# Performance work log

Hardware: AMD Instinct MI355X
Metric: run time of the kernel (lower is better)

Reference implementation:

```python
"""Two layers of a hybrid causal decoder trunk with parallel gated token mixers.

Input  x: (BATCH, SEQ, D_MODEL) float32 residual stream (no embedding layer).
Output  : (BATCH, SEQ, D_MODEL) after DEPTH layers and a final RMSNorm.

N_META learned meta tokens are prepended and form their own leading chunk. They
are left-padded with masked slots so the chunk boundaries of the real frames do
not move. The meta tokens are dropped from the output.

Each layer has four sub-layers in order:
  1. x += 1/2 * SwiGLU(RMSNorm(x))
  2. x += Mixer(RMSNorm(x))
  3. x += 1/2 * SwiGLU(RMSNorm(x))
Mixer: one combined input projection is split column-wise among four parallel
branches:
  A  forgetting attention (FoX)
  B  multi-head latent attention with a decoupled rotary key
  C  chunked gated DeltaNet with a short causal conv
  D  RG-LRU with a width-4 causal conv
Each branch is projected to D_MODEL and scaled by its own per-channel sigmoid
gate computed from the normalised input. The gated branches are summed and
passed through one output projection.
"""
import math
import jax, jax.numpy as jnp
from jax import lax

D_MODEL = 1024
BATCH = 16
SEQ = 4096
DEPTH = 2

N_META = 16
BLOCK = 128
PAD_LEN = BLOCK - N_META
EPS = 1e-6
NEG_INF = -1e30

N_BRANCH = 4
D_BRANCH = 256

FOX_HEADS = 4
FOX_DH = 64

MLA_HEADS = 4
MLA_NOPE = 64
MLA_ROPE = 32
MLA_DV = 64
MLA_Q_RANK = 192
MLA_KV_RANK = 128
ROPE_BASE = 10000.0

GDN_HEADS = 4
GDN_DK = 64
GDN_DV = 64
GDN_CONV = 4
GDN_CHUNK = 64

LRU_WIDTH = 256
LRU_BLOCKS = 4
LRU_CONV = 4
LRU_C = 8.0

D_FF = 2816

OFF_FOX_QKV = 0
OFF_FOX_F = OFF_FOX_QKV + 3 * FOX_HEADS * FOX_DH
OFF_MLA_CQ = OFF_FOX_F + FOX_HEADS
OFF_MLA_CKV = OFF_MLA_CQ + MLA_Q_RANK
OFF_MLA_KR = OFF_MLA_CKV + MLA_KV_RANK
OFF_GDN_QKV = OFF_MLA_KR + MLA_ROPE
OFF_GDN_A = OFF_GDN_QKV + GDN_HEADS * (2 * GDN_DK + GDN_DV)
OFF_GDN_B = OFF_GDN_A + GDN_HEADS
OFF_GDN_G = OFF_GDN_B + GDN_HEADS
OFF_LRU = OFF_GDN_G + GDN_HEADS * GDN_DV
N_IN = OFF_LRU + LRU_WIDTH


def rmsnorm(x, g):
    xf = x.astype(jnp.float32)
    y = xf * lax.rsqrt(jnp.mean(xf * xf, axis=-1, keepdims=True) + EPS)
    return y.astype(x.dtype) * g


def l2norm(x):
    return x * lax.rsqrt(jnp.sum(x * x, axis=-1, keepdims=True) + EPS)


def swiglu(h, wi, wo):
    gu = h @ wi
    g, u = jnp.split(gu, 2, axis=-1)
    return (jax.nn.silu(g) * u) @ wo


def causal_dwconv(x, w):
    K, C = w.shape
    return lax.conv_general_dilated(
        x, w[:, None, :].astype(x.dtype), window_strides=(1,), padding=[(K - 1, 0)],
        dimension_numbers=('NWC', 'WIO', 'NWC'), feature_group_count=C)


def rope(x, cos, sin):
    half = x.shape[-1] // 2
    x1, x2 = x[..., :half], x[..., half:]
    return jnp.concatenate([x1 * cos - x2 * sin, x2 * cos + x1 * sin], axis=-1)


def blocked_causal_attention(q, k, v, scale, cum=None):
    """Causal softmax attention swept over BLOCK-query blocks.
    q, k: (B, H, T, dk); v: (B, H, T, dv).
    cum: optional (B, H, T) float32 cumulative log forget gate; logit[t, s] += cum[t] - cum[s].
    Key slots before PAD_LEN are masked."""
    B, H, T, dk = q.shape
    nb = T // BLOCK
    kpos = jnp.arange(T)
    key_ok = kpos >= PAD_LEN
    q_blocks = jnp.moveaxis(q.reshape(B, H, nb, BLOCK, dk), 2, 0)
    xs = (jnp.arange(nb), q_blocks)
    if cum is not None:
        xs = xs + (jnp.moveaxis(cum.reshape(B, H, nb, BLOCK), 2, 0),)

    def one_block(blk):
        i, q_i = blk[0], blk[1]
        s = jnp.einsum('bhqd,bhkd->bhqk', q_i, k, preferred_element_type=jnp.float32) * scale
        if cum is not None:
            s = s + blk[2][..., :, None] - cum[:, :, None, :]
        qpos = i * BLOCK + jnp.arange(BLOCK)
        mask = (kpos[None, :] <= qpos[:, None]) & key_ok[None, :]
        s = jnp.where(mask, s, NEG_INF)
        prob = jax.nn.softmax(s, axis=-1)
        return jnp.einsum('bhqk,bhkd->bhqd', prob.astype(v.dtype), v)

    out = lax.map(one_block, xs)
    return jnp.moveaxis(out, 0, 2).reshape(B, H, T, v.shape[-1])


def fox_branch(p, b_f):
    B, T, _ = p.shape
    qkv = p[..., OFF_FOX_QKV:OFF_FOX_F].reshape(B, T, 3, FOX_HEADS, FOX_DH)
    q = qkv[:, :, 0].transpose(0, 2, 1, 3)
    k = qkv[:, :, 1].transpose(0, 2, 1, 3)
    v = qkv[:, :, 2].transpose(0, 2, 1, 3)
    log_f = jax.nn.log_sigmoid((p[..., OFF_FOX_F:OFF_MLA_CQ] + b_f).astype(jnp.float32))
    cum = jnp.cumsum(log_f, axis=1).transpose(0, 2, 1)
    o = blocked_causal_attention(q, k, v, FOX_DH ** -0.5, cum)
    return o.transpose(0, 2, 1, 3).reshape(B, T, FOX_HEADS * FOX_DH)


def mla_branch(p, g_qn, w_q_up, g_kvn, w_kv_up, cos, sin):
    B, T, _ = p.shape
    cq = rmsnorm(p[..., OFF_MLA_CQ:OFF_MLA_CKV], g_qn)
    q = (cq @ w_q_up).reshape(B, T, MLA_HEADS, MLA_NOPE + MLA_ROPE)
    ckv = rmsnorm(p[..., OFF_MLA_CKV:OFF_MLA_KR], g_kvn)
    kv = (ckv @ w_kv_up).reshape(B, T, MLA_HEADS, MLA_NOPE + MLA_DV)
    k_rope = rope(p[..., OFF_MLA_KR:OFF_GDN_QKV], cos, sin)
    q_rope = rope(q[..., MLA_NOPE:], cos[:, None], sin[:, None])
    q = jnp.concatenate([q[..., :MLA_NOPE], q_rope], axis=-1)
    k = jnp.concatenate([kv[..., :MLA_NOPE],
                         jnp.broadcast_to(k_rope[:, :, None], (B, T, MLA_HEADS, MLA_ROPE))], axis=-1)
    v = kv[..., MLA_NOPE:]
    o = blocked_causal_attention(q.transpose(0, 2, 1, 3), k.transpose(0, 2, 1, 3),
                                 v.transpose(0, 2, 1, 3), (MLA_NOPE + MLA_ROPE) ** -0.5)
    return o.transpose(0, 2, 1, 3).reshape(B, T, MLA_HEADS * MLA_DV)


def gdn_branch(p, conv_w, a_log, dt_bias, g_on):
    B, T, _ = p.shape
    H, DK, DV, C = GDN_HEADS, GDN_DK, GDN_DV, GDN_CHUNK
    f32 = jnp.float32
    qkv = jax.nn.silu(causal_dwconv(p[..., OFF_GDN_QKV:OFF_GDN_A], conv_w)).astype(f32)
    q = l2norm(qkv[..., :H * DK].reshape(B, T, H, DK)) * DK ** -0.5
    k = l2norm(qkv[..., H * DK:2 * H * DK].reshape(B, T, H, DK))
    v = qkv[..., 2 * H * DK:].reshape(B, T, H, DV)
    beta = jax.nn.sigmoid(p[..., OFF_GDN_B:OFF_GDN_G].astype(f32))
    g = -jnp.exp(a_log.astype(f32)) * jax.nn.softplus(
        p[..., OFF_GDN_A:OFF_GDN_B].astype(f32) + dt_bias.astype(f32))
    nc = T // C

    def chunks(t):
        return jnp.moveaxis(t, 2, 1).reshape((B, H, nc, C) + t.shape[3:])

    q, k, v, beta, g = chunks(q), chunks(k), chunks(v), chunks(beta), chunks(g)
    G = jnp.cumsum(g, axis=-1)
    idx = jnp.arange(C)
    strict = idx[:, None] > idx[None, :]
    incl = idx[:, None] >= idx[None, :]
    decay = jnp.exp(jnp.where(incl, G[..., :, None] - G[..., None, :], NEG_INF))
    kb = k * beta[..., None]
    vb = v * beta[..., None]
    m = jnp.eye(C, dtype=f32) + jnp.where(
        strict, jnp.einsum('bhnik,bhnjk->bhnij', kb, k) * decay, 0.0)
    rhs = jnp.concatenate([kb * jnp.exp(G)[..., None], vb], axis=-1)
    sol = lax.linalg.triangular_solve(m, rhs, left_side=True, lower=True, unit_diagonal=True)
    w, u = sol[..., :DK], sol[..., DK:]
    qk = jnp.where(incl, jnp.einsum('bhnik,bhnjk->bhnij', q, k) * decay, 0.0)
    q_dec = q * jnp.exp(G)[..., None]
    k_dec = k * jnp.exp(G[..., -1:] - G)[..., None]
    g_last = jnp.exp(G[..., -1])
    xs = (jnp.moveaxis(q_dec, 2, 0), jnp.moveaxis(k_dec, 2, 0), jnp.moveaxis(w, 2, 0),
          jnp.moveaxis(u, 2, 0), jnp.moveaxis(qk, 2, 0), jnp.moveaxis(g_last, 2, 0))

    def step(S, inp):
        q_c, k_c, w_c, u_c, qk_c, gl_c = inp
        v_new = u_c - jnp.einsum('bhck,bhkv->bhcv', w_c, S)
        o_c = jnp.einsum('bhck,bhkv->bhcv', q_c, S) + jnp.einsum('bhij,bhjv->bhiv', qk_c, v_new)
        S = S * gl_c[..., None, None] + jnp.einsum('bhck,bhcv->bhkv', k_c, v_new)
        return S, o_c

    S0 = jnp.zeros((B, H, DK, DV), f32)
    _, o = lax.scan(step, S0, xs)
    o = jnp.moveaxis(o, 0, 2).reshape(B, H, T, DV).transpose(0, 2, 1, 3)
    gate = jax.nn.silu(p[..., OFF_GDN_G:OFF_LRU].astype(f32)).reshape(B, T, H, DV)
    o = rmsnorm(o, g_on) * gate
    return o.reshape(B, T, H * DV).astype(p.dtype)


def rglru_branch(p, valid, conv_w, conv_b, w_a, b_a, w_x, b_x, lam):
    B, T, _ = p.shape
    f32 = jnp.float32
    xr = causal_dwconv(p[..., OFF_LRU:N_IN], conv_w) + conv_b
    xr = jnp.where(valid[None, :, None], xr, 0)
    xb = xr.reshape(B, T, LRU_BLOCKS, LRU_WIDTH // LRU_BLOCKS)
    r = jax.nn.sigmoid(jnp.einsum('btni,nij->btnj', xb, w_a).reshape(B, T, LRU_WIDTH) + b_a).astype(f32)
    ig = jax.nn.sigmoid(jnp.einsum('btni,nij->btnj', xb, w_x).reshape(B, T, LRU_WIDTH) + b_x).astype(f32)
    log_a = -LRU_C * r * jax.nn.softplus(-lam.astype(f32))
    a = jnp.exp(log_a)
    b = jnp.sqrt(-jnp.expm1(2.0 * log_a)) * ig * xr.astype(f32)

    def combine(e1, e2):
        return (e1[0] * e2[0], e2[0] * e1[1] + e2[1])

    _, h = lax.associative_scan(combine, (a, b), axis=1)
    return h.astype(p.dtype)


def hybrid_mixer(u, valid, cos, sin, w_in, fox_bf, mla_gq, mla_wq, mla_gkv, mla_wkv,
                 gdn_conv, gdn_alog, gdn_dtb, gdn_gon, lru_conv, lru_conv_b, lru_wa, lru_ba,
                 lru_wx, lru_bx, lru_lam, w_gate, b_gate, w_branch, w_out):
    p = u @ w_in
    ys = (fox_branch(p, fox_bf),
          mla_branch(p, mla_gq, mla_wq, mla_gkv, mla_wkv, cos, sin),
          gdn_branch(p, gdn_conv, gdn_alog, gdn_dtb, gdn_gon),
          rglru_branch(p, valid, lru_conv, lru_conv_b, lru_wa, lru_ba, lru_wx, lru_bx, lru_lam))
    merged = jax.nn.sigmoid(u @ w_gate[0] + b_gate[0]) * (ys[0] @ w_branch[0])
    for n in range(1, N_BRANCH):
        merged = merged + jax.nn.sigmoid(u @ w_gate[n] + b_gate[n]) * (ys[n] @ w_branch[n])
    return merged @ w_out


def setup_inputs(seed: int = 0) -> dict:
    key = jax.random.key(seed)
    k = jax.random.split(key, 32)
    f32 = jnp.float32
    D, L, F = D_MODEL, DEPTH, D_FF

    def nrm(i, shape, scale):
        return scale * jax.random.normal(k[i], shape, f32)

    def gain(i, shape):
        return 1.0 + 0.02 * jax.random.normal(k[i], shape, f32)

    u_a = jax.random.uniform(k[22], (L, LRU_WIDTH), f32, 0.9, 0.999)
    a_base = u_a ** (1.0 / LRU_C)
    lru_lam = jnp.log(a_base) - jnp.log1p(-a_base)
    dt = jnp.exp(jax.random.uniform(k[14], (L, GDN_HEADS), f32, math.log(1e-3), math.log(1e-1)))
    gdn_dtb = dt + jnp.log(-jnp.expm1(-dt))
    gdn_alog = jnp.log(jax.random.uniform(k[13], (L, GDN_HEADS), f32, 1.0, 16.0))
    return {
        "x": nrm(0, (BATCH, SEQ, D), 1.0),
        "meta": nrm(1, (N_META, D), 1.0),
        "ln_ffn1": gain(2, (L, D)),
        "ffn1_wi": nrm(3, (L, D, 2 * F), D ** -0.5),
        "ffn1_wo": nrm(4, (L, F, D), F ** -0.5),
        "ln_mix": gain(5, (L, D)),
        "w_in": nrm(6, (L, D, N_IN), D ** -0.5),
        "fox_bf": 3.0 + nrm(7, (L, FOX_HEADS), 0.1),
        "mla_gq": gain(8, (L, MLA_Q_RANK)),
        "mla_wq": nrm(9, (L, MLA_Q_RANK, MLA_HEADS * (MLA_NOPE + MLA_ROPE)), MLA_Q_RANK ** -0.5),
        "mla_gkv": gain(10, (L, MLA_KV_RANK)),
        "mla_wkv": nrm(11, (L, MLA_KV_RANK, MLA_HEADS * (MLA_NOPE + MLA_DV)), MLA_KV_RANK ** -0.5),
        "gdn_conv": nrm(12, (L, GDN_CONV, GDN_HEADS * (2 * GDN_DK + GDN_DV)), GDN_CONV ** -0.5),
        "gdn_alog": gdn_alog,
        "gdn_dtb": gdn_dtb,
        "gdn_gon": gain(15, (L, GDN_DV)),
        "lru_conv": nrm(16, (L, LRU_CONV, LRU_WIDTH), LRU_CONV ** -0.5),
        "lru_conv_b": nrm(17, (L, LRU_WIDTH), 0.01),
        "lru_wa": nrm(18, (L, LRU_BLOCKS, LRU_WIDTH // LRU_BLOCKS, LRU_WIDTH // LRU_BLOCKS), (LRU_WIDTH // LRU_BLOCKS) ** -0.5),
        "lru_ba": nrm(19, (L, LRU_WIDTH), 0.01),
        "lru_wx": nrm(20, (L, LRU_BLOCKS, LRU_WIDTH // LRU_BLOCKS, LRU_WIDTH // LRU_BLOCKS), (LRU_WIDTH // LRU_BLOCKS) ** -0.5),
        "lru_bx": nrm(21, (L, LRU_WIDTH), 0.01),
        "lru_lam": lru_lam,
        "w_gate": nrm(23, (L, N_BRANCH, D, D), D ** -0.5),
        "b_gate": nrm(24, (L, N_BRANCH, D), 0.01),
        "w_branch": nrm(25, (L, N_BRANCH, D_BRANCH, D), D_BRANCH ** -0.5),
        "w_out": nrm(26, (L, D, D), D ** -0.5),
        "ln_ffn2": gain(27, (L, D)),
        "ffn2_wi": nrm(28, (L, D, 2 * F), D ** -0.5),
        "ffn2_wo": nrm(29, (L, F, D), F ** -0.5),
        "ln_final": gain(30, (D,)),
    }


def reference(x, meta, ln_ffn1, ffn1_wi, ffn1_wo, ln_mix, w_in, fox_bf, mla_gq, mla_wq,
              mla_gkv, mla_wkv, gdn_conv, gdn_alog, gdn_dtb, gdn_gon, lru_conv, lru_conv_b,
              lru_wa, lru_ba, lru_wx, lru_bx, lru_lam, w_gate, b_gate, w_branch, w_out,
              ln_ffn2, ffn2_wi, ffn2_wo, ln_final):
    B, S, D = x.shape
    T = BLOCK + S
    h = jnp.concatenate([jnp.zeros((B, PAD_LEN, D), x.dtype),
                         jnp.broadcast_to(meta.astype(x.dtype)[None], (B, N_META, D)), x], axis=1)
    pos = jnp.arange(T)
    valid = pos >= PAD_LEN
    rel = (pos - PAD_LEN).astype(jnp.float32)
    inv_freq = ROPE_BASE ** (-(jnp.arange(0, MLA_ROPE, 2, dtype=jnp.float32) / MLA_ROPE))
    ang = rel[:, None] * inv_freq[None, :]
    cos = jnp.cos(ang).astype(x.dtype)
    sin = jnp.sin(ang).astype(x.dtype)
    for l in range(DEPTH):
        h = h + 0.5 * swiglu(rmsnorm(h, ln_ffn1[l]), ffn1_wi[l], ffn1_wo[l])
        u = jnp.where(valid[None, :, None], rmsnorm(h, ln_mix[l]), 0)
        h = h + hybrid_mixer(u, valid, cos, sin, w_in[l], fox_bf[l], mla_gq[l], mla_wq[l],
                             mla_gkv[l], mla_wkv[l], gdn_conv[l], gdn_alog[l], gdn_dtb[l],
                             gdn_gon[l], lru_conv[l], lru_conv_b[l], lru_wa[l], lru_ba[l],
                             lru_wx[l], lru_bx[l], lru_lam[l], w_gate[l], b_gate[l],
                             w_branch[l], w_out[l])
        h = h + 0.5 * swiglu(rmsnorm(h, ln_ffn2[l]), ffn2_wi[l], ffn2_wo[l])
    y = rmsnorm(h, ln_final)
    return y[:, BLOCK:]
```

## Files before the change

kernel.hip:

```cpp
#include <hip/hip_runtime.h>
#include <hip/hip_cooperative_groups.h>
#include <cstdio>
#include <cstring>
namespace cg = cooperative_groups;

#ifndef REP_MASK
#define REP_MASK 0
#endif
#ifndef GK_MASK
#define GK_MASK 0xff
#endif
#ifndef EN_MASK
#define EN_MASK 0xff
#endif
#ifndef ONE_LAUNCH
#define ONE_LAUNCH 1
#endif

#define LAS __attribute__((address_space(3)))
typedef unsigned short bf16_t;
typedef short bf16x8 __attribute__((ext_vector_type(8)));
typedef float f32x4 __attribute__((ext_vector_type(4)));
typedef float f32x16 __attribute__((ext_vector_type(16)));
typedef unsigned u32x4 __attribute__((ext_vector_type(4)));
typedef unsigned u32x2 __attribute__((ext_vector_type(2)));

constexpr int NB = 16, TT = 4224, NT = NB * TT, DM = 1024, FF = 2816, PADL = 112, PN = 2560;
constexpr int HR = NT / 2;
constexpr float EPS = 1e-6f, LOG2E = 1.4426950408889634f;
constexpr int NTHR = 512, LDS_BYTES = 131072;
constexpr int PC_FQ = 0, PC_FK = 256, PC_FV = 512, PC_CQ = 768, PC_CKV = 960, PC_KR = 1088, PC_GQ = 1120, PC_GK = 1376, PC_GV = 1632,
              PC_GG = 1888, PC_LRU = 2144, PC_FF = 2400, PC_GA = 2404, PC_GB = 2408;
constexpr size_t W_WI1 = 0, W_WO1 = W_WI1 + 5632ull * 1024 * 2, W_WI2 = W_WO1 + 1024ull * 2816 * 2, W_WO2 = W_WI2 + 5632ull * 1024 * 2,
                 W_WIN = W_WO2 + 1024ull * 2816 * 2, W_WUP = W_WIN + 2560ull * 1024 * 2, W_WG = W_WUP + 1024ull * 384 * 2,
                 W_WB = W_WG + 4096ull * 1024 * 2, W_WOUT = W_WB + 4096ull * 256 * 2, W_LAYER = W_WOUT + 1024ull * 1024 * 2;
constexpr size_t OFF_H = 0, OFF_W = OFF_H + (size_t)NT * DM * 4, OFF_UN = OFF_W + 2 * W_LAYER, OFF_BIG = OFF_UN + (size_t)NT * DM * 2,
                 OFF_REST = OFF_BIG + (size_t)NT * FF * 2;
constexpr size_t OFF_AMLA = OFF_REST, OFF_QM = OFF_AMLA + (size_t)NT * 384 * 2, OFF_KM = OFF_QM + (size_t)NT * 384 * 2,
                 OFF_CUM = OFF_KM + (size_t)NT * 384 * 2, OFF_ROPE = OFF_CUM + (size_t)NB * 4 * TT * 4, WS_END = OFF_ROPE + (size_t)TT * 32 * 4;
constexpr size_t OFF_MERGED = OFF_REST;
static_assert(WS_END <= (1ull << 30), "workspace");
constexpr size_t OO_YS = 0, OO_VM = OO_YS + (size_t)NT * 1024 * 2, OO_GW = OO_VM + (size_t)NT * 256 * 2,
                 OO_GU = OO_GW + (size_t)NB * 4 * 66 * 4096 * 2, OO_END = OO_GU + (size_t)NB * 4 * 66 * 4096 * 2;
static_assert(OO_END <= (size_t)NB * 4096 * 1024 * 4, "out scratch");

struct KP { const float* in[31]; char* ws; char* out; int lo, hi;
    __device__ __forceinline__ const float* inp(int i) const { return in[i]; } };
typedef KP KPA;

__device__ __forceinline__ unsigned cvt_pk_bf16(float lo, float hi) { unsigned r; asm("v_cvt_pk_bf16_f32 %0, %1, %2" : "=v"(r) : "v"(lo), "v"(hi)); return r; }
__device__ __forceinline__ bf16_t f2bf(float f) { return (bf16_t)(cvt_pk_bf16(f, 0.f) & 0xffffu); }
__device__ __forceinline__ float bf2f(bf16_t b) { return __uint_as_float(((unsigned)b) << 16); }
__device__ __forceinline__ float bflo(unsigned w) { return __uint_as_float(w << 16); }
__device__ __forceinline__ float bfhi(unsigned w) { return __uint_as_float(w & 0xffff0000u); }
__device__ __forceinline__ float sigmoidf_(float x) { return __builtin_amdgcn_rcpf(1.0f + __expf(-x)); }
__device__ __forceinline__ float siluf_(float x) { return x * sigmoidf_(x); }
__device__ __forceinline__ int otid() { int t = threadIdx.x; asm volatile("" : "+v"(t)); return t; }
__device__ __forceinline__ int obid() { return (int)blockIdx.x; }
__device__ __forceinline__ int ogdim() { return (int)gridDim.x; }
__device__ __forceinline__ float wave_sum(float v) {
#pragma unroll
    for (int o = 32; o >= 1; o >>= 1) v += __shfl_xor(v, o);
    return v;
}

namespace pg8 {
constexpr int BM = 256, BK = 64, HALF = 128, HTB = HALF * BK * 2, NXCD = 8, WGM = 8;
__device__ __forceinline__ int lds_byte(int r, int c) { const int st = (r >> 4) * 2 + (c >> 5), rr = r & 15, cc = c & 31, ob = rr * 64 + cc * 2; return st * 1024 + (ob ^ (((ob >> 9) & 1) << 5)); }
__device__ __forceinline__ void stage_rc(int b, int& R, int& C) { const int st = b / 1024, sb = b % 1024, swz = sb ^ (((sb >> 9) & 1) << 5); R = (st >> 1) * 16 + swz / 64; C = (st & 1) * 32 + (swz % 64) / 2; }
__device__ __forceinline__ int perm32(int rho) { const int n = rho >> 4, i = rho & 15; return 8 * (i >> 2) + 4 * n + (i & 3); }

__device__ __forceinline__ const char* uptr(const char* p) { const unsigned long long v = (unsigned long long)p;
    const unsigned lo = __builtin_amdgcn_readfirstlane((unsigned)v), hi = __builtin_amdgcn_readfirstlane((unsigned)(v >> 32)); return (const char*)(((unsigned long long)hi << 32) | lo); }
struct Unit { int pm, pn; const char* pa; const char* pb; };
struct Sched {
    int nM, nN, nwg, G, c, mode; const char* A; const char* B; size_t tA, tB;
    __device__ void init(int nM_, int nN_, int G_, int c_, int mode_, const void* A_, int lda, const void* B_, int ldb) {
        nM = nM_; nN = nN_; nwg = nM * nN; G = G_; c = c_; mode = mode_; A = (const char*)A_; B = (const char*)B_; tA = (size_t)BM * lda * 2; tB = (size_t)BM * ldb * 2; }
    __device__ bool next(int i, Unit& u) const {
        const long L = (long)i * G + c; if (L >= nwg) return false;
        int wgid = (int)L; { const int q = nwg / NXCD, r = nwg % NXCD, xcd = wgid % NXCD, off = wgid / NXCD; wgid = (xcd < r ? xcd * (q + 1) : r * (q + 1) + (xcd - r) * q) + off; }
        const int nig = WGM * nN, gid = wgid / nig, fm = gid * WGM, gsz = (nM - fm) < WGM ? (nM - fm) : WGM;
        u.pm = fm + ((wgid % nig) % gsz); u.pn = (wgid % nig) / gsz;
        if (mode == 0) { u.pa = A + (size_t)u.pm * tA; u.pb = B + (size_t)u.pn * tB; }
        else { const int g = u.pn >> 2, q = u.pn & 3; u.pa = A + (size_t)u.pm * tA + (size_t)g * 512; u.pb = B + (size_t)g * (1024ull * 256 * 2) + (size_t)q * tB; }
        return true;
    }
};

template <class Epi>
__device__ __forceinline__ void gemm_phase(LAS unsigned char* lds, int K, int lda, int ldb, const Sched& S, const Epi& E) {
    const int tid = otid(), wid = __builtin_amdgcn_readfirstlane(tid >> 6), lane = tid & 63, wr = wid >> 2, wc = wid & 3, fr = lane & 15, fq = lane >> 4;
    const int nt = K / BK;
    unsigned voffA[2], voffB[2];
#pragma unroll
    for (int i = 0; i < 2; ++i) { int R, C; stage_rc(tid * 16 + i * 8192, R, C); const int Rb = Epi::PERM ? ((R & ~31) + perm32(R & 31)) : R;
        voffA[i] = (unsigned)(R * lda + C) * 2u; voffB[i] = (unsigned)(Rb * ldb + C) * 2u; }
    const size_t kstep = (size_t)(BK * 2);
    const size_t hA = (size_t)HALF * lda * 2, hB = (size_t)HALF * ldb * 2;
    const unsigned ldsw = (unsigned)wid * 1024u;
    const int aoff = lds_byte(wr * 64 + fr, fq * 8), boff = lds_byte(wc * 32 + fr, fq * 8);
#define PG8_SA(b, h) (((b) * 2 + (h)) * HTB)
#define PG8_SB(b, h) ((4 + (b) * 2 + (h)) * HTB)
#define PG8_STAGE(bufoff, gbase, voff) do { const char* _ub = (const char*)(gbase); _Pragma("unroll") for (int _i = 0; _i < 2; ++_i) { unsigned _vo = (voff)[_i]; asm volatile("" : "+v"(_vo)); \
        __builtin_amdgcn_global_load_lds((const unsigned*)(_ub + _vo), (LAS unsigned*)(lds + (bufoff) + ldsw + _i * 8192), 16, 0, 0); } } while (0)
#define PG8_LDA(dst, b, h) do { _Pragma("unroll") for (int m = 0; m < 4; ++m) _Pragma("unroll") for (int k = 0; k < 2; ++k) dst[m][k] = *(const LAS bf16x8*)(lds + PG8_SA(b, h) + aoff + m * 2048 + k * 1024); } while (0)
#define PG8_LDB(dst, b, h) do { _Pragma("unroll") for (int n = 0; n < 2; ++n) _Pragma("unroll") for (int k = 0; k < 2; ++k) dst[n][k] = *(const LAS bf16x8*)(lds + PG8_SB(b, h) + boff + n * 2048 + k * 1024); } while (0)
#define PG8_MMA(ai, bj, At, Bt) do { __builtin_amdgcn_s_setprio(1); _Pragma("unroll") for (int m = 0; m < 4; ++m) _Pragma("unroll") for (int n = 0; n < 2; ++n) _Pragma("unroll") for (int k = 0; k < 2; ++k) \
        acc[ai][bj][m][n] = __builtin_amdgcn_mfma_f32_16x16x32_bf16(Bt[n][k], At[m][k], acc[ai][bj][m][n], 0, 0, 0); __builtin_amdgcn_s_setprio(0); } while (0)
#define PG8_WAIT_V(n) asm volatile("s_waitcnt vmcnt(" #n ")" ::: "memory")
#define PG8_WAIT_L(n) asm volatile("s_waitcnt lgkmcnt(" #n ")" ::: "memory")
#define PG8_BAR __builtin_amdgcn_s_barrier()
#define PG8_SCHED __builtin_amdgcn_sched_barrier(0)
    Unit cur, nxt; int ui = 0;
    if (!S.next(0, cur)) return;
    f32x4 acc[2][2][4][2];
#pragma unroll
    for (int a = 0; a < 2; ++a)
#pragma unroll
        for (int b = 0; b < 2; ++b)
#pragma unroll
            for (int m = 0; m < 4; ++m)
#pragma unroll
                for (int n = 0; n < 2; ++n) acc[a][b][m][n] = (f32x4){0.f, 0.f, 0.f, 0.f};
    bf16x8 At[4][2], B0[2][2], B1[2][2];
    const char* cA = cur.pa; const char* cB = cur.pb;
    PG8_STAGE(PG8_SB(0, 0), cB, voffB); PG8_STAGE(PG8_SA(0, 0), cA, voffA); PG8_STAGE(PG8_SB(0, 1), cB + hB, voffB); PG8_STAGE(PG8_SA(0, 1), cA + hA, voffA);
    if (wr == 1) PG8_BAR;
    PG8_WAIT_V(4); PG8_BAR;
    PG8_STAGE(PG8_SB(1, 0), cB + kstep, voffB); PG8_STAGE(PG8_SA(1, 0), cA + kstep, voffA); PG8_STAGE(PG8_SB(1, 1), cB + hB + kstep, voffB);
    PG8_WAIT_V(6); PG8_BAR;
    for (;;) {
        const bool has_next = S.next(ui + 1, nxt);
        const char* nA = has_next ? nxt.pa : cA; const char* nB = has_next ? nxt.pb : cB;
        for (int t = 0; t < nt; t += 2) {
            const bool last = (t == nt - 2);
            const char* a1 = cA + (size_t)(t + 1) * kstep;
            const char* a2 = last ? nA : cA + (size_t)(t + 2) * kstep; const char* b2 = last ? nB : cB + (size_t)(t + 2) * kstep;
            const char* a3 = a2 + kstep; const char* b3 = b2 + kstep;
            PG8_LDB(B0, 0, 0); PG8_SCHED; PG8_LDA(At, 0, 0); PG8_STAGE(PG8_SA(1, 1), a1 + hA, voffA);
            PG8_WAIT_L(8); PG8_BAR; PG8_WAIT_L(0); PG8_MMA(0, 0, At, B0); PG8_BAR; PG8_SCHED;
            PG8_LDB(B1, 0, 1); PG8_STAGE(PG8_SB(0, 0), b2, voffB);
            PG8_BAR; PG8_WAIT_L(0); PG8_MMA(0, 1, At, B1); PG8_BAR;
            PG8_LDA(At, 0, 1); PG8_STAGE(PG8_SA(0, 0), a2, voffA);
            PG8_BAR; PG8_WAIT_L(0); PG8_MMA(1, 0, At, B0); PG8_BAR; PG8_SCHED;
            PG8_STAGE(PG8_SB(0, 1), b2 + hB, voffB);
            PG8_WAIT_V(6); PG8_BAR; PG8_MMA(1, 1, At, B1); PG8_BAR;
            PG8_LDB(B0, 1, 0); PG8_SCHED; PG8_LDA(At, 1, 0); PG8_STAGE(PG8_SA(0, 1), a2 + hA, voffA);
            PG8_WAIT_L(8); PG8_BAR; PG8_WAIT_L(0); PG8_MMA(0, 0, At, B0); PG8_BAR; PG8_SCHED;
            PG8_LDB(B1, 1, 1); PG8_STAGE(PG8_SB(1, 0), b3, voffB);
            PG8_BAR; PG8_WAIT_L(0); PG8_MMA(0, 1, At, B1); PG8_BAR;
            PG8_LDA(At, 1, 1); PG8_STAGE(PG8_SA(1, 0), a3, voffA);
            PG8_BAR; PG8_WAIT_L(0); PG8_MMA(1, 0, At, B0); PG8_BAR; PG8_SCHED;
            PG8_STAGE(PG8_SB(1, 1), b3 + hB, voffB);
            PG8_WAIT_V(6); PG8_BAR; PG8_MMA(1, 1, At, B1); PG8_BAR;
        }
        E(acc, cur, wr, wc, fr, fq);
        if (!has_next) break;
#pragma unroll
        for (int a = 0; a < 2; ++a)
#pragma unroll
            for (int b = 0; b < 2; ++b)
#pragma unroll
                for (int m = 0; m < 4; ++m)
#pragma unroll
                    for (int n = 0; n < 2; ++n) acc[a][b][m][n] = (f32x4){0.f, 0.f, 0.f, 0.f};
        cur = nxt; cA = nA; cB = nB; ++ui;
    }
    PG8_WAIT_V(0);
    if (wr == 0) PG8_BAR;
    PG8_BAR;
#undef PG8_SA
#undef PG8_SB
#undef PG8_STAGE
#undef PG8_LDA
#undef PG8_LDB
#undef PG8_MMA
#undef PG8_WAIT_V
#undef PG8_WAIT_L
#undef PG8_BAR
#undef PG8_SCHED
}

typedef f32x4 Acc[2][2][4][2];

struct EpiSwiglu {
    static constexpr bool PERM = true;
    bf16_t* O;
    __device__ __forceinline__ void operator()(const Acc& acc, const Unit& u, int wr, int wc, int fr, int fq) const {
        const int row0 = u.pm * BM + wr * 64 + fr, col0 = u.pn * 128 + wc * 32 + 8 * fq;
#pragma unroll
        for (int ai = 0; ai < 2; ++ai)
#pragma unroll
            for (int m = 0; m < 4; ++m) {
                const f32x4 g0 = acc[ai][0][m][0], g1 = acc[ai][0][m][1], u0 = acc[ai][1][m][0], u1 = acc[ai][1][m][1];
                u32x4 w;
                w.x = cvt_pk_bf16(siluf_(g0[0]) * u0[0], siluf_(g0[1]) * u0[1]); w.y = cvt_pk_bf16(siluf_(g0[2]) * u0[2], siluf_(g0[3]) * u0[3]);
                w.z = cvt_pk_bf16(siluf_(g1[0]) * u1[0], siluf_(g1[1]) * u1[1]); w.w = cvt_pk_bf16(siluf_(g1[2]) * u1[2], siluf_(g1[3]) * u1[3]);
                *(u32x4*)(O + (size_t)(row0 + ai * HALF + m * 16) * FF + col0) = w;
            }
    }
};
struct EpiResid {
    static constexpr bool PERM = false;
    float* H; float alpha;
    __device__ __forceinline__ void operator()(const Acc& acc, const Unit& u, int wr, int wc, int fr, int fq) const {
        const int row0 = u.pm * BM + wr * 64 + fr, col0 = u.pn * BM + wc * 32 + 4 * fq;
#pragma unroll
        for (int ai = 0; ai < 2; ++ai)
#pragma unroll
            for (int m = 0; m < 4; ++m) { float* rowp = H + (size_t)(row0 + ai * HALF + m * 16) * DM + col0;
#pragma unroll
                for (int bj = 0; bj < 2; ++bj)
#pragma unroll
                    for (int n = 0; n < 2; ++n) { f32x4 v = *(f32x4*)(rowp + bj * HALF + n * 16); v += acc[ai][bj][m][n] * alpha; *(f32x4*)(rowp + bj * HALF + n * 16) = v; } }
    }
};
struct EpiBf16 {
    static constexpr bool PERM = true;
    bf16_t* O; int ldc; int ymode;
    __device__ __forceinline__ void operator()(const Acc& acc, const Unit& u, int wr, int wc, int fr, int fq) const {
        const int row0 = u.pm * BM + wr * 64 + fr;
        bf16_t* base = O; int colt = u.pn * BM;
        if (ymode) { base += (size_t)(u.pn >> 2) * HR * 1024; colt = (u.pn & 3) * BM; }
        const int col0 = colt + wc * 32 + 8 * fq;
#pragma unroll
        for (int ai = 0; ai < 2; ++ai)
#pragma unroll
            for (int m = 0; m < 4; ++m) { bf16_t* rowp = base + (size_t)(row0 + ai * HALF + m * 16) * ldc + col0;
#pragma unroll
                for (int bj = 0; bj < 2; ++bj) { const f32x4 v0 = acc[ai][bj][m][0], v1 = acc[ai][bj][m][1];
                    u32x4 w; w.x = cvt_pk_bf16(v0[0], v0[1]); w.y = cvt_pk_bf16(v0[2], v0[3]); w.z = cvt_pk_bf16(v1[0], v1[1]); w.w = cvt_pk_bf16(v1[2], v1[3]);
                    *(u32x4*)(rowp + bj * HALF) = w; } }
    }
};
struct EpiMlaUp {
    static constexpr bool PERM = false;
    bf16_t* Qm; bf16_t* Km; bf16_t* Vm;
    __device__ __forceinline__ void operator()(const Acc& acc, const Unit& u, int wr, int wc, int fr, int fq) const {
        const int row0 = u.pm * BM + wr * 64 + fr;
#pragma unroll
        for (int bj = 0; bj < 2; ++bj) {
            const int g32 = u.pn * 8 + bj * 4 + wc;
            if (g32 >= 28) continue;
            if (g32 < 12) {
                {
#pragma unroll
                    for (int ai = 0; ai < 2; ++ai)
#pragma unroll
                        for (int m = 0; m < 4; ++m) { const size_t r = (size_t)(row0 + ai * HALF + m * 16);
#pragma unroll
                            for (int n = 0; n < 2; ++n) { const f32x4 v = acc[ai][bj][m][n]; u32x2 w; w.x = cvt_pk_bf16(v[0], v[1]); w.y = cvt_pk_bf16(v[2], v[3]);
                                *(u32x2*)(Qm + r * 384 + g32 * 32 + n * 16 + 4 * fq) = w; } }
                }
            } else {
                const int cc = (g32 - 12) * 32, hh = cc >> 7, w_ = cc & 127;
                bf16_t* dst; int ld;
                if (w_ < 64) { dst = Km + hh * 96 + w_; ld = 384; } else { dst = Vm + hh * 64 + (w_ - 64); ld = 256; }
#pragma unroll
                for (int ai = 0; ai < 2; ++ai)
#pragma unroll
                    for (int m = 0; m < 4; ++m) { const size_t r = (size_t)(row0 + ai * HALF + m * 16);
#pragma unroll
                        for (int n = 0; n < 2; ++n) { const f32x4 v = acc[ai][bj][m][n]; u32x2 w; w.x = cvt_pk_bf16(v[0], v[1]); w.y = cvt_pk_bf16(v[2], v[3]);
                            *(u32x2*)(dst + r * ld + n * 16 + 4 * fq) = w; } }
            }
        }
    }
};
struct EpiGate {
    static constexpr bool PERM = false;
    bf16_t* Mg; const bf16_t* Y; const float* bg; int rowoff;
    __device__ __forceinline__ void operator()(const Acc& acc, const Unit& u, int wr, int wc, int fr, int fq) const {
        const int row0 = u.pm * BM + wr * 64 + fr, colr = u.pn * 64 + wc * 16 + 4 * fq;
        f32x4 bv[4];
#pragma unroll
        for (int g = 0; g < 4; ++g) bv[g] = *(const f32x4*)(bg + g * 1024 + colr);
#pragma unroll
        for (int ai = 0; ai < 2; ++ai)
#pragma unroll
            for (int m = 0; m < 4; ++m) { const int rl = row0 + ai * HALF + m * 16;
                f32x4 s = (f32x4){0.f, 0.f, 0.f, 0.f};
#pragma unroll
                for (int bj = 0; bj < 2; ++bj)
#pragma unroll
                    for (int n = 0; n < 2; ++n) { const int g = 2 * bj + n; const f32x4 a = acc[ai][bj][m][n] + bv[g];
                        const u32x2 y = *(const u32x2*)(Y + ((size_t)g * HR + rl) * 1024 + colr);
                        s[0] += sigmoidf_(a[0]) * bflo(y.x); s[1] += sigmoidf_(a[1]) * bfhi(y.x); s[2] += sigmoidf_(a[2]) * bflo(y.y); s[3] += sigmoidf_(a[3]) * bfhi(y.y); }
                u32x2 w; w.x = cvt_pk_bf16(s[0], s[1]); w.y = cvt_pk_bf16(s[2], s[3]);
                *(u32x2*)(Mg + (size_t)(rowoff + rl) * 1024 + colr) = w; }
    }
};
}

__device__ __forceinline__ int win_map(int m) {
    if (m < 768) return m;
    if (m < 1888) return m + 4;
    if (m < 2400) return m + 12;
    if (m < 2404) return m - 1632;
    if (m < 2412) return m - 512;
    return -1;
}
template <int job>
__device__ __forceinline__ float wfetch(const KP& p, int l, int n, int k) {
    if constexpr (job == 0 || job == 2) { const int pn = n >> 8, bj = (n >> 7) & 1, c = n & 127; const float* s = (job == 0 ? p.inp(3) : p.inp(28)) + (size_t)l * 1024 * 5632; return s[(size_t)k * 5632 + bj * FF + pn * 128 + c]; }
    else if constexpr (job == 1 || job == 3) { const float* s = (job == 1 ? p.inp(4) : p.inp(29)) + (size_t)l * FF * 1024; return s[(size_t)k * 1024 + n]; }
    else if constexpr (job == 4) { const int o = win_map(n); return o < 0 ? 0.f : p.inp(6)[(size_t)l * 1024 * 2412 + (size_t)k * 2412 + o]; }
    else if constexpr (job == 5) { const int pn = n >> 8, bj = (n >> 7) & 1, wc = (n >> 5) & 3, nn = (n >> 4) & 1, fq = (n >> 2) & 3, j = n & 3; const int g = 2 * bj + nn, col = 64 * pn + 16 * wc + 4 * fq + j;
              return p.inp(23)[((size_t)(l * 4 + g) * 1024 + k) * 1024 + col]; }
    else if constexpr (job == 6) { const int g = n >> 10, col = n & 1023; return p.inp(25)[((size_t)(l * 4 + g) * 256 + k) * 1024 + col]; }
    else if constexpr (job == 7) return p.inp(26)[(size_t)l * 1024 * 1024 + (size_t)k * 1024 + n];
    else {
        if (n < 384) return k < 192 ? p.inp(9)[(size_t)l * 192 * 384 + (size_t)k * 384 + n] : 0.f;
        if (n < 896) return (k >= 192 && k < 320) ? p.inp(11)[(size_t)l * 128 * 512 + (size_t)(k - 192) * 512 + (n - 384)] : 0.f;
        return 0.f; }
}
template <int job>
__device__ __forceinline__ void prep_job(const KP& p, LAS unsigned char* lds, int rot) {
    constexpr int jNp[9] = {5632, 1024, 5632, 1024, 2560, 4096, 4096, 1024, 1024};
    constexpr int jKp[9] = {1024, 2816, 1024, 2816, 1024, 1024, 256, 1024, 384};
    constexpr size_t jOff[9] = {W_WI1, W_WO1, W_WI2, W_WO2, W_WIN, W_WG, W_WB, W_WOUT, W_WUP};
    constexpr int Np = jNp[job], Kp = jKp[job], nkt = Kp / 64, cnt = (Np / 64) * nkt;
    const int tid = otid(), G = ogdim();
    LAS float* tile = (LAS float*)lds;
    for (int it = (obid() + rot) % G; it < 2 * cnt; it += G) {
        const int l = it / cnt, rr = it % cnt;
        const int n0 = (rr / nkt) * 64, k0 = (rr % nkt) * 64;
        const int nn = tid & 63, kk0 = tid >> 6;
#pragma unroll
        for (int i = 0; i < 8; ++i) { const int kk = kk0 + 8 * i; tile[kk * 65 + nn] = wfetch<job>(p, l, n0 + nn, k0 + kk); }
        __syncthreads();
        { const int n2 = tid >> 3, kg = tid & 7; float v[8];
#pragma unroll
          for (int e = 0; e < 8; ++e) v[e] = tile[(kg * 8 + e) * 65 + n2];
          u32x4 w; w.x = cvt_pk_bf16(v[0], v[1]); w.y = cvt_pk_bf16(v[2], v[3]); w.z = cvt_pk_bf16(v[4], v[5]); w.w = cvt_pk_bf16(v[6], v[7]);
          bf16_t* dst = (bf16_t*)(p.ws + OFF_W + (size_t)l * W_LAYER + jOff[job]);
          *(u32x4*)(dst + (size_t)(n0 + n2) * Kp + k0 + kg * 8) = w; }
        __syncthreads();
    }
}
__device__ __forceinline__ void phase_prep(const KP& p, LAS unsigned char* lds) {
    const int tid = otid();
    prep_job<0>(p, lds, 0); prep_job<1>(p, lds, 0); prep_job<2>(p, lds, 0); prep_job<3>(p, lds, 128); prep_job<4>(p, lds, 0);
    prep_job<5>(p, lds, 0); prep_job<6>(p, lds, 0); prep_job<7>(p, lds, 0); prep_job<8>(p, lds, 64);
    float* rope = (float*)(p.ws + OFF_ROPE);
    for (int i = obid() * NTHR + tid; i < TT * 16; i += ogdim() * NTHR) {
        const int t = i >> 4, f = i & 15;
        const float inv = powf(10000.0f, -(float)f * (1.0f / 16.0f));
        const float ang = (float)(t - PADL) * inv;
        rope[i] = cosf(ang); rope[TT * 16 + i] = sinf(ang);
    }
}

__device__ __forceinline__ void phase_rmsnorm(const KP& p, const float* g, int mode) {
    const int tid = otid(), wid = tid >> 6, lane = tid & 63;
    float* H = (float*)(p.ws + OFF_H); bf16_t* UN = (bf16_t*)(p.ws + OFF_UN);
    f32x4 gv[4];
#pragma unroll
    for (int i = 0; i < 4; ++i) gv[i] = *(const f32x4*)(g + i * 256 + lane * 4);
    for (int row = obid() * 8 + wid; row < NT; row += ogdim() * 8) {
        const int b = row / TT, t = row % TT;
        if (mode == 3 && t < 128) continue;
        f32x4 v[4];
        if (mode == 2) {
            const float* src = t < PADL ? nullptr : (t < 128 ? p.inp(1) + (size_t)(t - PADL) * DM : p.inp(0) + ((size_t)b * 4096 + (t - 128)) * DM);
#pragma unroll
            for (int i = 0; i < 4; ++i) { v[i] = src ? *(const f32x4*)(src + i * 256 + lane * 4) : (f32x4){0.f, 0.f, 0.f, 0.f}; *(f32x4*)(H + (size_t)row * DM + i * 256 + lane * 4) = v[i]; }
        } else {
#pragma unroll
            for (int i = 0; i < 4; ++i) v[i] = *(const f32x4*)(H + (size_t)row * DM + i * 256 + lane * 4);
        }
        float ss = 0.f;
#pragma unroll
        for (int i = 0; i < 4; ++i) ss += v[i][0] * v[i][0] + v[i][1] * v[i][1] + v[i][2] * v[i][2] + v[i][3] * v[i][3];
        ss = wave_sum(ss);
        float rstd = rsqrtf(ss * (1.0f / DM) + EPS);
        if (mode == 1 && t < PADL) rstd = 0.f;
        if (mode == 3) {
            float* o = (float*)p.out + ((size_t)b * 4096 + (t - 128)) * DM;
#pragma unroll
            for (int i = 0; i < 4; ++i) *(f32x4*)(o + i * 256 + lane * 4) = v[i] * rstd * gv[i];
        } else {
#pragma unroll
            for (int i = 0; i < 4; ++i) { const f32x4 y = v[i] * rstd * gv[i]; u32x2 w; w.x = cvt_pk_bf16(y[0], y[1]); w.y = cvt_pk_bf16(y[2], y[3]);
                *(u32x2*)(UN + (size_t)row * DM + i * 256 + lane * 4) = w; }
        }
    }
}

__device__ __forceinline__ void phase_mla_pre(const KP& p, int l) {
    const int tid = otid(), wid = tid >> 6, lane = tid & 63;
    const bf16_t* P = (const bf16_t*)(p.ws + OFF_BIG); bf16_t* A = (bf16_t*)(p.ws + OFF_AMLA); bf16_t* Km = (bf16_t*)(p.ws + OFF_KM);
    const float* rope = (const float*)(p.ws + OFF_ROPE);
    const float* gq = p.inp(8) + l * 192; const float* gkv = p.inp(10) + l * 128;
    const float gq0 = gq[lane], gq1 = gq[lane + 64], gq2 = gq[lane + 128], gk0 = gkv[lane], gk1 = gkv[lane + 64];
    for (int row = obid() * 8 + wid; row < NT; row += ogdim() * 8) {
        const bf16_t* pr = P + (size_t)row * PN; const int t = row % TT;
        const float c0 = bf2f(pr[PC_CQ + lane]), c1 = bf2f(pr[PC_CQ + 64 + lane]), c2 = bf2f(pr[PC_CQ + 128 + lane]);
        const float k0 = bf2f(pr[PC_CKV + lane]), k1 = bf2f(pr[PC_CKV + 64 + lane]);
        const float sq = wave_sum(c0 * c0 + c1 * c1 + c2 * c2), sk = wave_sum(k0 * k0 + k1 * k1);
        const float rq = rsqrtf(sq * (1.0f / 192.0f) + EPS), rk = rsqrtf(sk * (1.0f / 128.0f) + EPS);
        bf16_t* ar = A + (size_t)row * 384;
        ar[lane] = f2bf(c0 * rq * gq0); ar[lane + 64] = f2bf(c1 * rq * gq1); ar[lane + 128] = f2bf(c2 * rq * gq2);
        ar[192 + lane] = f2bf(k0 * rk * gk0); ar[256 + lane] = f2bf(k1 * rk * gk1); ar[320 + lane] = 0;
        if (lane < 16) {
            const float x1 = bf2f(pr[PC_KR + lane]), x2 = bf2f(pr[PC_KR + 16 + lane]);
            const float cs = rope[t * 16 + lane], sn = rope[TT * 16 + t * 16 + lane];
            const bf16_t o1 = f2bf(x1 * cs - x2 * sn), o2 = f2bf(x2 * cs + x1 * sn);
            bf16_t* kr = Km + (size_t)row * 384;
#pragma unroll
            for (int hh = 0; hh < 4; ++hh) { kr[hh * 96 + 64 + lane] = o1; kr[hh * 96 + 80 + lane] = o2; }
        }
    }
}
__device__ __forceinline__ void phase_fox_cum(const KP& p, int l) {
    const int tid = otid(), wid = tid >> 6, lane = tid & 63;
    const int gw = obid() * 8 + wid;
    if (gw >= NB * 4) return;
    const int b = gw >> 2, h = gw & 3;
    const bf16_t* P = (const bf16_t*)(p.ws + OFF_BIG); float* cum = (float*)(p.ws + OFF_CUM) + (size_t)gw * TT;
    const float bf = p.inp(7)[l * 4 + h];
    float carry = 0.f;
    for (int t0 = 0; t0 < TT; t0 += 64) {
        const int t = t0 + lane;
        float v = 0.f;
        if (t >= PADL) { const float x = bf2f(P[((size_t)b * TT + t) * PN + PC_FF + h]) + bf; v = fminf(x, 0.f) - log1pf(expf(-fabsf(x))); }
#pragma unroll
        for (int o = 1; o < 64; o <<= 1) { const float u = __shfl_up(v, o); if (lane >= o) v += u; }
        v += carry;
        cum[t] = v * LOG2E;
        carry = __shfl(v, 63);
    }
}

constexpr int GS = 72;
template <bool SWAP>
__device__ __forceinline__ f32x4 mma_nt(const LAS bf16_t* A, const LAS bf16_t* B, int ti, int tj, int lane, f32x4 acc) {
    const int fr = lane & 15, fq = lane >> 4;
#pragma unroll
    for (int ks = 0; ks < 2; ++ks) {
        const bf16x8 a = *(const LAS bf16x8*)(A + (ti * 16 + fr) * GS + ks * 32 + fq * 8);
        const bf16x8 b = *(const LAS bf16x8*)(B + (tj * 16 + fr) * GS + ks * 32 + fq * 8);
        acc = SWAP ? __builtin_amdgcn_mfma_f32_16x16x32_bf16(b, a, acc, 0, 0, 0) : __builtin_amdgcn_mfma_f32_16x16x32_bf16(a, b, acc, 0, 0, 0);
    }
    return acc;
}

__device__ __forceinline__ void lru_item(const KP& p, int l, LAS unsigned char* lds, int item) {
    const int tid = otid(), wid = tid >> 6, lane = tid & 63, j = tid & 63, tq = tid >> 6, fr = lane & 15, fq = lane >> 4;
    const int b = item >> 2, n = item & 3, c = n * 64 + j;
    const bf16_t* P = (const bf16_t*)(p.ws + OFF_BIG) + (size_t)b * TT * PN + PC_LRU + c;
    bf16_t* YS = (bf16_t*)(p.out + OO_YS) + (size_t)b * TT * 1024 + 768 + n * 64;
    LAS float* xs = (LAS float*)lds;
    LAS float* as = xs + 4096;
    LAS float* bs = as + 4096;
    LAS bf16_t* Xb = (LAS bf16_t*)(bs + 4096);
    LAS bf16_t* WaT = Xb + 64 * GS;
    LAS bf16_t* WxT = WaT + 64 * GS;
    const float* cw = p.inp(16) + (size_t)l * 4 * 256;
    const float w0 = cw[c], w1 = cw[256 + c], w2 = cw[512 + c], w3 = cw[768 + c], cb = p.inp(17)[l * 256 + c];
    __syncthreads();
    { const float* WA = p.inp(18) + ((size_t)(l * 4 + n)) * 4096; const float* WX = p.inp(20) + ((size_t)(l * 4 + n)) * 4096;
      for (int e = tid; e < 4096; e += NTHR) { const int i = e >> 6, jj = e & 63; WaT[jj * GS + i] = f2bf(WA[e]); WxT[jj * GS + i] = f2bf(WX[e]); } }
    for (int e = tid; e < 64 * 64; e += NTHR) YS[(size_t)(e >> 6) * 1024 + (e & 63)] = 0;
    float gba[2], gbx[2], gc[2];
#pragma unroll
    for (int q = 0; q < 2; ++q) { const int ch = n * 64 + ((wid * 2 + q) & 3) * 16 + fr;
        gba[q] = p.inp(19)[l * 256 + ch]; gbx[q] = p.inp(21)[l * 256 + ch]; gc[q] = -8.0f * log1pf(expf(-p.inp(22)[l * 256 + ch])); }
    float hst = 0.f;
    bf16_t xr_[11];
#define LRU_LOAD(t0_) do { const int tb_ = (t0_) + tq * 8; _Pragma("unroll") for (int e = 0; e < 11; ++e) xr_[e] = P[(size_t)(tb_ - 3 + e) * PN]; } while (0)
    LRU_LOAD(64);
    for (int t0 = 64; t0 < TT; t0 += 64) {
        {
            float x[11];
#pragma unroll
            for (int e = 0; e < 11; ++e) x[e] = bf2f(xr_[e]);
#pragma unroll
            for (int e = 0; e < 8; ++e) { float xr = cb + w0 * x[e] + w1 * x[e + 1] + w2 * x[e + 2] + w3 * x[e + 3]; if (t0 + tq * 8 + e < PADL) xr = 0.f;
                xs[(tq * 8 + e) * 64 + j] = xr; Xb[(tq * 8 + e) * GS + j] = f2bf(xr); }
        }
        if (t0 + 64 < TT) LRU_LOAD(t0 + 64);
        __syncthreads();
#pragma unroll
        for (int q = 0; q < 2; ++q) { const int tile = wid * 2 + q, ti = tile >> 2, tj = tile & 3;
            const f32x4 ca = mma_nt<false>(Xb, WaT, ti, tj, lane, (f32x4){0.f, 0.f, 0.f, 0.f});
            const f32x4 cx = mma_nt<false>(Xb, WxT, ti, tj, lane, (f32x4){0.f, 0.f, 0.f, 0.f});
#pragma unroll
            for (int e = 0; e < 4; ++e) { const int idx = (ti * 16 + 4 * fq + e) * 64 + tj * 16 + fr;
                const float r = sigmoidf_(ca[e] + gba[q]), ig = sigmoidf_(cx[e] + gbx[q]);
                const float la = gc[q] * r, x2 = 2.0f * la;
                const float om = (x2 > -0.25f) ? -x2 * (1.0f + x2 * (0.5f + x2 * (0.16666667f + x2 * (0.041666668f + x2 * (0.0083333338f + x2 * 0.0013888889f))))) : 1.0f - __expf(x2);
                as[idx] = __expf(la); bs[idx] = __builtin_sqrtf(om) * ig * xs[idx]; }
        }
        __syncthreads();
        if (wid == 0) {
#pragma unroll 8
            for (int t = 0; t < 64; ++t) { hst = as[t * 64 + lane] * hst + bs[t * 64 + lane]; YS[(size_t)(t0 + t) * 1024 + lane] = f2bf(hst); }
        }
    }
#undef LRU_LOAD
    __syncthreads();
}

__device__ __forceinline__ void gdn_gates_v(float araw, float braw, float A, float dtb, int lane, LAS float* betas, LAS float* Gs) {
    const float z = araw + dtb; const float spz = fmaxf(z, 0.f) + log1pf(expf(-fabsf(z)));
    float g = -A * spz;
#pragma unroll
    for (int o = 1; o < 64; o <<= 1) { const float u = __shfl_up(g, o); if (lane >= o) g += u; }
    betas[lane] = 1.0f / (1.0f + expf(-braw)); Gs[lane] = g;
}

__device__ __forceinline__ void gdn_pre_pair(const KP& p, int l, LAS unsigned char* lds, int pair) {
    const int tid = otid(), hf = tid >> 8, lt = tid & 255, wl = lt >> 6, lane = tid & 63, fr = lane & 15, fq = lane >> 4;
    const int cid = pair * 2 + hf, n = cid % 66, bh = cid / 66, b = bh >> 2, h = bh & 3, t0 = n * 64;
    const bool act = n != 0;
    bf16_t* GW = (bf16_t*)(p.out + OO_GW) + (size_t)cid * 4096; bf16_t* GU = (bf16_t*)(p.out + OO_GU) + (size_t)cid * 4096;
    LAS float* Kf = (LAS float*)(lds + hf * 61440);
    LAS float* Vf = Kf + 4096;
    LAS float* Mm = Vf + 4096;
    LAS float* betas = Mm + 4096; LAS float* Gs = betas + 64;
    LAS bf16_t* Kc = (LAS bf16_t*)(Gs + 64);
    const bf16_t* Pb = (const bf16_t*)(p.ws + OFF_BIG) + (size_t)b * TT * PN;
    const float* cw = p.inp(12) + (size_t)l * 4 * 768;
    __syncthreads();
    if (act) {
        const int ch = lt & 63, tq = lt >> 6, tb = t0 + tq * 16;
#pragma unroll
        for (int kv = 0; kv < 2; ++kv) {
            const bf16_t* P = Pb + (kv ? PC_GV : PC_GK) + h * 64 + ch; const float* w = cw + (kv ? 512 : 256) + h * 64 + ch; LAS float* dst = kv ? Vf : Kf;
            const float w0 = w[0], w1 = w[768], w2 = w[1536], w3 = w[2304];
            float x[19];
#pragma unroll
            for (int e = 0; e < 19; ++e) x[e] = bf2f(P[(size_t)(tb - 3 + e) * PN]);
#pragma unroll
            for (int e = 0; e < 16; ++e) dst[(tq * 16 + e) * 64 + ch] = siluf_(w0 * x[e] + w1 * x[e + 1] + w2 * x[e + 2] + w3 * x[e + 3]);
        }
        if (wl == 0) { const bf16_t* pr = Pb + (size_t)(t0 + lane) * PN;
            gdn_gates_v(bf2f(pr[PC_GA + h]), bf2f(pr[PC_GB + h]), expf(p.inp(13)[l * 4 + h]), p.inp(14)[l * 4 + h], lane, betas, Gs); }
    }
    __syncthreads();
    if (act) {
        const int row = lt >> 2, seg = lt & 3; float v[16]; float ss = 0.f;
#pragma unroll
        for (int e = 0; e < 16; ++e) { v[e] = Kf[row * 64 + seg * 16 + e]; ss += v[e] * v[e]; }
        ss += __shfl_xor(ss, 1); ss += __shfl_xor(ss, 2);
        const float rs = rsqrtf(ss + EPS);
#pragma unroll
        for (int e = 0; e < 16; ++e) { v[e] *= rs; Kf[row * 64 + seg * 16 + e] = v[e]; }
#pragma unroll
        for (int q = 0; q < 2; ++q) { u32x4 w; w.x = cvt_pk_bf16(v[8 * q], v[8 * q + 1]); w.y = cvt_pk_bf16(v[8 * q + 2], v[8 * q + 3]); w.z = cvt_pk_bf16(v[8 * q + 4], v[8 * q + 5]); w.w = cvt_pk_bf16(v[8 * q + 6], v[8 * q + 7]);
            *(LAS u32x4*)(Kc + row * GS + seg * 16 + q * 8) = w; }
    }
    __syncthreads();
    if (act) {
#pragma unroll
        for (int q = 0; q < 4; ++q) { const int tile = wl * 4 + q, ti = tile >> 2, tj = tile & 3;
            const f32x4 d = mma_nt<false>(Kc, Kc, ti, tj, lane, (f32x4){0.f, 0.f, 0.f, 0.f});
            const int i = tj * 16 + fr, j0 = ti * 16 + 4 * fq; const float bi = betas[i], gi = Gs[i];
            f32x4 o;
#pragma unroll
            for (int e = 0; e < 4; ++e) { const int jj = j0 + e; o[e] = (i > jj) ? bi * d[e] * __expf(gi - Gs[jj]) : 0.f; }
            *(LAS f32x4*)(Mm + i * 64 + j0) = o; }
    }
    __syncthreads();
    if (act && lt < 128) {
        const int col = lt & 63; const bool isw = lt < 64;
        float s[64];
#pragma unroll
        for (int i = 0; i < 64; ++i) {
            const float bi = betas[i];
            float r = isw ? Kf[i * 64 + col] * bi * __expf(Gs[i]) : Vf[i * 64 + col] * bi;
#pragma unroll
            for (int j4 = 0; j4 < (i + 3) / 4; ++j4) { const f32x4 mv = *(const LAS f32x4*)(Mm + i * 64 + j4 * 4);
#pragma unroll
                for (int e = 0; e < 4; ++e) if (j4 * 4 + e < i) r -= mv[e] * s[j4 * 4 + e]; }
            s[i] = r;
            if (isw) GW[i * 64 + col] = f2bf(r);
        }
        if (!isw) {
#pragma unroll
            for (int q = 0; q < 8; ++q) { u32x4 w; w.x = cvt_pk_bf16(s[q * 8], s[q * 8 + 1]); w.y = cvt_pk_bf16(s[q * 8 + 2], s[q * 8 + 3]); w.z = cvt_pk_bf16(s[q * 8 + 4], s[q * 8 + 5]); w.w = cvt_pk_bf16(s[q * 8 + 6], s[q * 8 + 7]);
                *(u32x4*)(GU + col * 64 + q * 8) = w; }
        }
    }
}

__device__ __forceinline__ void gdn_scan_item(const KP& p, int l, LAS unsigned char* lds, int bh) {
    const int tid = otid(), wid = tid >> 6, lane = tid & 63, fr = lane & 15, fq = lane >> 4;
    const int b = bh >> 2, h = bh & 3;
    LAS float* Qf = (LAS float*)lds;
    LAS float* Kf = Qf + 4096;
    LAS float* betas = Kf + 4096; LAS float* Gs = betas + 64;
    LAS bf16_t* Qc = (LAS bf16_t*)(Gs + 64);
    LAS bf16_t* Kc = Qc + 64 * GS; LAS bf16_t* QD = Kc + 64 * GS; LAS bf16_t* KDT = QD + 64 * GS; LAS bf16_t* QK = KDT + 64 * GS;
    LAS bf16_t* Wc = QK + 64 * GS; LAS bf16_t* ST = Wc + 64 * GS; LAS bf16_t* VNT = ST + 64 * GS; LAS bf16_t* UT = VNT + 64 * GS;
    const bf16_t* Pb = (const bf16_t*)(p.ws + OFF_BIG) + (size_t)b * TT * PN;
    const float* cw = p.inp(12) + (size_t)l * 4 * 768;
    bf16_t* YS = (bf16_t*)(p.out + OO_YS) + (size_t)b * TT * 1024 + 512 + h * 64;
    const float* gon = p.inp(15) + l * 64;
    const int ch = tid & 63, tq = tid >> 6, row = tid >> 3, seg = tid & 7;
    const float wq0 = cw[h * 64 + ch], wq1 = cw[768 + h * 64 + ch], wq2 = cw[1536 + h * 64 + ch], wq3 = cw[2304 + h * 64 + ch];
    const float wk0 = cw[256 + h * 64 + ch], wk1 = cw[768 + 256 + h * 64 + ch], wk2 = cw[1536 + 256 + h * 64 + ch], wk3 = cw[2304 + 256 + h * 64 + ch];
    const float Adec = expf(p.inp(13)[l * 4 + h]), dtb = p.inp(14)[l * 4 + h];
    const bf16_t* Pq = Pb + PC_GQ + h * 64 + ch; const bf16_t* Pk = Pb + PC_GK + h * 64 + ch;
    const bf16_t* GWb = (const bf16_t*)(p.out + OO_GW) + (size_t)bh * 66 * 4096 + row * 64 + seg * 8;
    const bf16_t* GUb = (const bf16_t*)(p.out + OO_GU) + (size_t)bh * 66 * 4096 + row * 64 + seg * 8;
    __syncthreads();
    for (int e = tid; e < 64 * GS / 2; e += NTHR) ((LAS unsigned*)ST)[e] = 0u;
    for (int e = tid; e < 64 * 16; e += NTHR) *(u32x2*)(YS + (size_t)(e >> 4) * 1024 + (e & 15) * 4) = (u32x2){0u, 0u};
    f32x4 Sacc[2] = {(f32x4){0.f, 0.f, 0.f, 0.f}, (f32x4){0.f, 0.f, 0.f, 0.f}};
    bf16_t xq[11], xk[11]; u32x4 wreg, ureg; bf16_t araw = 0, braw = 0; u32x2 ggn[4], ggc[4];
#pragma unroll
    for (int tv = 0; tv < 4; ++tv) { ggn[tv] = (u32x2){0u, 0u}; ggc[tv] = (u32x2){0u, 0u}; }
#define GDN_LOAD(n_) do { const int t0_ = (n_) * 64, tb_ = t0_ + tq * 8; \
        _Pragma("unroll") for (int e = 0; e < 11; ++e) { xq[e] = Pq[(size_t)(tb_ - 3 + e) * PN]; xk[e] = Pk[(size_t)(tb_ - 3 + e) * PN]; } \
        wreg = *(const u32x4*)(GWb + (size_t)(n_) * 4096); ureg = *(const u32x4*)(GUb + (size_t)(n_) * 4096); \
        if (wid == 0) { const bf16_t* pr_ = Pb + (size_t)(t0_ + lane) * PN; araw = pr_[PC_GA + h]; braw = pr_[PC_GB + h]; } \
        if (wid < 4) { const bf16_t* gp_ = Pb + (size_t)(t0_ + wid * 16 + fr) * PN + PC_GG + h * 64 + 4 * fq; \
            _Pragma("unroll") for (int tv = 0; tv < 4; ++tv) ggn[tv] = *(const u32x2*)(gp_ + tv * 16); } } while (0)
    GDN_LOAD(1);
    for (int n = 1; n < 66; ++n) {
        const int t0 = n * 64;
        {
            float x[11];
#pragma unroll
            for (int e = 0; e < 11; ++e) x[e] = bf2f(xq[e]);
#pragma unroll
            for (int e = 0; e < 8; ++e) Qf[(tq * 8 + e) * 64 + ch] = siluf_(wq0 * x[e] + wq1 * x[e + 1] + wq2 * x[e + 2] + wq3 * x[e + 3]);
#pragma unroll
            for (int e = 0; e < 11; ++e) x[e] = bf2f(xk[e]);
#pragma unroll
            for (int e = 0; e < 8; ++e) Kf[(tq * 8 + e) * 64 + ch] = siluf_(wk0 * x[e] + wk1 * x[e + 1] + wk2 * x[e + 2] + wk3 * x[e + 3]);
            if (wid == 0) gdn_gates_v(bf2f(araw), bf2f(braw), Adec, dtb, lane, betas, Gs);
            *(LAS u32x4*)(Wc + row * GS + seg * 8) = wreg; *(LAS u32x4*)(UT + row * GS + seg * 8) = ureg;
#pragma unroll
            for (int tv = 0; tv < 4; ++tv) ggc[tv] = ggn[tv];
        }
        if (n + 1 < 66) GDN_LOAD(n + 1);
        __syncthreads();
        {
            float q[8], k[8]; float sq = 0.f, sk = 0.f;
#pragma unroll
            for (int e = 0; e < 8; ++e) { q[e] = Qf[row * 64 + seg * 8 + e]; k[e] = Kf[row * 64 + seg * 8 + e]; sq += q[e] * q[e]; sk += k[e] * k[e]; }
            sq += __shfl_xor(sq, 1); sq += __shfl_xor(sq, 2); sq += __shfl_xor(sq, 4);
            sk += __shfl_xor(sk, 1); sk += __shfl_xor(sk, 2); sk += __shfl_xor(sk, 4);
            const float rq = rsqrtf(sq + EPS) * 0.125f, rk = rsqrtf(sk + EPS);
            const float g = Gs[row], eg = __expf(g), ekd = __expf(Gs[63] - g);
#pragma unroll
            for (int e = 0; e < 8; ++e) { q[e] *= rq; k[e] *= rk; }
            u32x4 w; w.x = cvt_pk_bf16(q[0], q[1]); w.y = cvt_pk_bf16(q[2], q[3]); w.z = cvt_pk_bf16(q[4], q[5]); w.w = cvt_pk_bf16(q[6], q[7]);
            *(LAS u32x4*)(Qc + row * GS + seg * 8) = w;
            w.x = cvt_pk_bf16(q[0] * eg, q[1] * eg); w.y = cvt_pk_bf16(q[2] * eg, q[3] * eg); w.z = cvt_pk_bf16(q[4] * eg, q[5] * eg); w.w = cvt_pk_bf16(q[6] * eg, q[7] * eg);
            *(LAS u32x4*)(QD + row * GS + seg * 8) = w;
            w.x = cvt_pk_bf16(k[0], k[1]); w.y = cvt_pk_bf16(k[2], k[3]); w.z = cvt_pk_bf16(k[4], k[5]); w.w = cvt_pk_bf16(k[6], k[7]);
            *(LAS u32x4*)(Kc + row * GS + seg * 8) = w;
#pragma unroll
            for (int e = 0; e < 8; ++e) KDT[(seg * 8 + e) * GS + row] = f2bf(k[e] * ekd);
        }
        __syncthreads();
        {
#pragma unroll
            for (int q = 0; q < 2; ++q) { const int tile = wid * 2 + q, ti = tile >> 2, tj = tile & 3;
                const f32x4 d = mma_nt<true>(Qc, Kc, ti, tj, lane, (f32x4){0.f, 0.f, 0.f, 0.f});
                const int i = ti * 16 + fr, j0 = tj * 16 + 4 * fq; const float gi = Gs[i];
                float o[4];
#pragma unroll
                for (int e = 0; e < 4; ++e) { const int jj = j0 + e; o[e] = (i >= jj) ? d[e] * __expf(gi - Gs[jj]) : 0.f; }
                u32x2 w; w.x = cvt_pk_bf16(o[0], o[1]); w.y = cvt_pk_bf16(o[2], o[3]);
                *(LAS u32x2*)(QK + i * GS + j0) = w; }
#pragma unroll
            for (int q = 0; q < 2; ++q) { const int tile = wid * 2 + q, ti = tile >> 2, tj = tile & 3;
                const f32x4 d = mma_nt<false>(Wc, ST, ti, tj, lane, (f32x4){0.f, 0.f, 0.f, 0.f});
                const int dv = tj * 16 + fr, c0 = ti * 16 + 4 * fq;
                const u32x2 uu = *(const LAS u32x2*)(UT + dv * GS + c0);
                u32x2 w; w.x = cvt_pk_bf16(bflo(uu.x) - d[0], bfhi(uu.x) - d[1]); w.y = cvt_pk_bf16(bflo(uu.y) - d[2], bfhi(uu.y) - d[3]);
                *(LAS u32x2*)(VNT + dv * GS + c0) = w; }
        }
        __syncthreads();
        {
            const float gl = __expf(Gs[63]);
            if (wid < 4) {
                f32x4 o[4];
#pragma unroll
                for (int tv = 0; tv < 4; ++tv) { o[tv] = mma_nt<true>(QD, ST, wid, tv, lane, (f32x4){0.f, 0.f, 0.f, 0.f}); o[tv] = mma_nt<true>(QK, VNT, wid, tv, lane, o[tv]); }
                float ss = 0.f;
#pragma unroll
                for (int tv = 0; tv < 4; ++tv) ss += o[tv][0] * o[tv][0] + o[tv][1] * o[tv][1] + o[tv][2] * o[tv][2] + o[tv][3] * o[tv][3];
                ss += __shfl_xor(ss, 16); ss += __shfl_xor(ss, 32);
                const float rs = rsqrtf(ss * (1.0f / 64.0f) + EPS);
                const int t = t0 + wid * 16 + fr;
#pragma unroll
                for (int tv = 0; tv < 4; ++tv) { const int dv = tv * 16 + 4 * fq;
                    const u32x2 gg = ggc[tv]; const f32x4 gn = *(const f32x4*)(gon + dv);
                    u32x2 w; w.x = cvt_pk_bf16(o[tv][0] * rs * gn[0] * siluf_(bflo(gg.x)), o[tv][1] * rs * gn[1] * siluf_(bfhi(gg.x)));
                    w.y = cvt_pk_bf16(o[tv][2] * rs * gn[2] * siluf_(bflo(gg.y)), o[tv][3] * rs * gn[3] * siluf_(bfhi(gg.y)));
                    if (t < PADL) { w.x = 0u; w.y = 0u; }
                    *(u32x2*)(YS + (size_t)t * 1024 + dv) = w; }
            }
#pragma unroll
            for (int q = 0; q < 2; ++q) { const int tile = wid * 2 + q, ti = tile >> 2, tj = tile & 3;
                Sacc[q] = mma_nt<false>(KDT, VNT, ti, tj, lane, Sacc[q] * gl); }
        }
        __syncthreads();
#pragma unroll
        for (int q = 0; q < 2; ++q) { const int tile = wid * 2 + q, ti = tile >> 2, tj = tile & 3;
            u32x2 w; w.x = cvt_pk_bf16(Sacc[q][0], Sacc[q][1]); w.y = cvt_pk_bf16(Sacc[q][2], Sacc[q][3]);
            *(LAS u32x2*)(ST + (tj * 16 + fr) * GS + ti * 16 + 4 * fq) = w; }
    }
#undef GDN_LOAD
    __syncthreads();
}

template <int DK, bool FOX>
__device__ __forceinline__ void attn_item(LAS unsigned char* lds, const bf16_t* Qp, int ldq, const bf16_t* Kp, int ldk, const bf16_t* Vp, int ldv,
                          const float* cum2, const float* rope, float c1, bf16_t* Op, int qt) {
    constexpr int KST = DK + 8, NDS = DK / 16, KPIECES = 64 * DK / 8;
    const int tid = otid(), wid = tid >> 6, lane = tid & 63, qi = lane & 31, half = lane >> 5;
    LAS bf16_t* Ks = (LAS bf16_t*)lds;
    LAS bf16_t* Vt = Ks + 64 * KST;
    LAS float* Cs = (LAS float*)(Vt + 64 * 72);
    const int q0 = qt * 256 + wid * 32, tq = q0 + qi;
    const bool wact = q0 < TT;
    bf16x8 qf[NDS];
#pragma unroll
    for (int ds = 0; ds < NDS; ++ds) qf[ds] = (tq < TT) ? *(const bf16x8*)(Qp + (size_t)tq * ldq + ds * 16 + 8 * half) : (bf16x8){0, 0, 0, 0, 0, 0, 0, 0};
    if (!FOX) {
        const int tr = tq < TT ? tq : TT - 1;
        const float* cs = rope + tr * 16 + 8 * half; const float* sn = rope + TT * 16 + tr * 16 + 8 * half;
        u32x4 a = *(u32x4*)&qf[NDS - 2], b = *(u32x4*)&qf[NDS - 1];
        unsigned aw[4] = {a.x, a.y, a.z, a.w}, bw[4] = {b.x, b.y, b.z, b.w};
#pragma unroll
        for (int e = 0; e < 4; ++e) { const float c0 = cs[2 * e], c1_ = cs[2 * e + 1], s0_ = sn[2 * e], s1_ = sn[2 * e + 1];
            const float x1l = bflo(aw[e]), x1h = bfhi(aw[e]), x2l = bflo(bw[e]), x2h = bfhi(bw[e]);
            aw[e] = cvt_pk_bf16(x1l * c0 - x2l * s0_, x1h * c1_ - x2h * s1_); bw[e] = cvt_pk_bf16(x2l * c0 + x1l * s0_, x2h * c1_ + x1h * s1_); }
        a = (u32x4){aw[0], aw[1], aw[2], aw[3]}; b = (u32x4){bw[0], bw[1], bw[2], bw[3]};
        qf[NDS - 2] = *(bf16x8*)&a; qf[NDS - 1] = *(bf16x8*)&b;
    }
    const float cq = FOX ? cum2[tq < TT ? tq : TT - 1] : 0.f;
    f32x16 o0, o1;
#pragma unroll
    for (int r = 0; r < 16; ++r) { o0[r] = 0.f; o1[r] = 0.f; }
    float mrow = -1e30f, lrow = 0.f;
    const int jmax = (4 * qt + 3) < 65 ? (4 * qt + 3) : 65;
    const int jw = (q0 + 31) >> 6;
    u32x4 kr0, kr1, vr; float cr = 0.f;
    const int kkey0 = tid / (DK / 8), kseg0 = tid % (DK / 8), kkey1 = (tid + 512) / (DK / 8), kseg1 = (tid + 512) % (DK / 8);
    const int vkey = tid >> 3, vseg = tid & 7;
    const int vpos = (vkey & ~15) + 8 * ((vkey >> 2) & 1) + 4 * ((vkey >> 3) & 1) + (vkey & 3);
#define ATT_PREFETCH(j) do { const size_t kb_ = (size_t)(j) * 64; \
        kr0 = *(const u32x4*)(Kp + (kb_ + kkey0) * ldk + kseg0 * 8); \
        if (KPIECES > 512 && tid + 512 < KPIECES) kr1 = *(const u32x4*)(Kp + (kb_ + kkey1) * ldk + kseg1 * 8); \
        vr = *(const u32x4*)(Vp + (kb_ + vkey) * ldv + vseg * 8); \
        if (FOX && tid < 64) cr = cum2[kb_ + tid]; } while (0)
    kr1 = (u32x4){0u, 0u, 0u, 0u};
    ATT_PREFETCH(1);
    for (int j = 1; j <= jmax; ++j) {
        __syncthreads();
        *(LAS u32x4*)(Ks + kkey0 * KST + kseg0 * 8) = kr0;
        if (KPIECES > 512 && tid + 512 < KPIECES) *(LAS u32x4*)(Ks + kkey1 * KST + kseg1 * 8) = kr1;
        {
            const unsigned w[4] = {vr.x, vr.y, vr.z, vr.w};
#pragma unroll
            for (int e = 0; e < 4; ++e) { Vt[(vseg * 8 + 2 * e) * 72 + vpos] = (bf16_t)(w[e] & 0xffffu); Vt[(vseg * 8 + 2 * e + 1) * 72 + vpos] = (bf16_t)(w[e] >> 16); }
        }
        if (FOX && tid < 64) Cs[tid] = cr;
        __syncthreads();
        if (j + 1 <= jmax) ATT_PREFETCH(j + 1);
        if (wact && j <= jw) {
            f32x16 s0, s1;
#pragma unroll
            for (int r = 0; r < 16; ++r) { s0[r] = 0.f; s1[r] = 0.f; }
#pragma unroll
            for (int ds = 0; ds < NDS; ++ds) {
                const bf16x8 a0 = *(const LAS bf16x8*)(Ks + qi * KST + ds * 16 + 8 * half);
                const bf16x8 a1 = *(const LAS bf16x8*)(Ks + (32 + qi) * KST + ds * 16 + 8 * half);
                s0 = __builtin_amdgcn_mfma_f32_32x32x16_bf16(a0, qf[ds], s0, 0, 0, 0);
                s1 = __builtin_amdgcn_mfma_f32_32x32x16_bf16(a1, qf[ds], s1, 0, 0, 0);
            }
            const bool need_mask = (j == 1) || (j * 64 + 63 > q0);
            float mx = -1e30f;
#pragma unroll
            for (int g = 0; g < 4; ++g) {
                f32x4 c0v = (f32x4){0.f, 0.f, 0.f, 0.f}, c1v = c0v;
                if (FOX) { c0v = *(const LAS f32x4*)(Cs + g * 8 + half * 4); c1v = *(const LAS f32x4*)(Cs + 32 + g * 8 + half * 4); }
#pragma unroll
                for (int e = 0; e < 4; ++e) { const int r = g * 4 + e; const int kl = g * 8 + half * 4 + e;
                    float x0 = s0[r] * c1, x1 = s1[r] * c1;
                    if (FOX) { x0 += cq - c0v[e]; x1 += cq - c1v[e]; }
                    if (need_mask) { const int key0 = j * 64 + kl, key1 = key0 + 32;
                        if (key0 < PADL || key0 > tq) x0 = -1e30f;
                        if (key1 < PADL || key1 > tq) x1 = -1e30f; }
                    s0[r] = x0; s1[r] = x1; mx = fmaxf(mx, fmaxf(x0, x1)); }
            }
            mx = fmaxf(mx, __shfl_xor(mx, 32));
            const float mnew = fmaxf(mrow, mx), alpha = exp2f(mrow - mnew);
            float rs = 0.f;
#pragma unroll
            for (int r = 0; r < 16; ++r) { s0[r] = exp2f(s0[r] - mnew); s1[r] = exp2f(s1[r] - mnew); rs += s0[r] + s1[r]; }
            rs += __shfl_xor(rs, 32);
            lrow = lrow * alpha + rs; mrow = mnew;
#pragma unroll
            for (int r = 0; r < 16; ++r) { o0[r] *= alpha; o1[r] *= alpha; }
#pragma unroll
            for (int s = 0; s < 4; ++s) {
                bf16x8 pf;
                {
                    unsigned w[4];
#pragma unroll
                    for (int e = 0; e < 4; ++e) { const int r = 8 * (s & 1) + 2 * e; w[e] = (s < 2) ? cvt_pk_bf16(s0[r], s0[r + 1]) : cvt_pk_bf16(s1[r], s1[r + 1]); }
                    u32x4 ww = (u32x4){w[0], w[1], w[2], w[3]}; pf = *(bf16x8*)&ww;
                }
                const bf16x8 v0 = *(const LAS bf16x8*)(Vt + qi * 72 + 16 * s + 8 * half);
                const bf16x8 v1 = *(const LAS bf16x8*)(Vt + (32 + qi) * 72 + 16 * s + 8 * half);
                o0 = __builtin_amdgcn_mfma_f32_32x32x16_bf16(v0, pf, o0, 0, 0, 0);
                o1 = __builtin_amdgcn_mfma_f32_32x32x16_bf16(v1, pf, o1, 0, 0, 0);
            }
        }
    }
#undef ATT_PREFETCH
    if (tq < TT) {
        const float inv = (tq >= PADL && lrow > 0.f) ? 1.0f / lrow : 0.f;
        bf16_t* orow = Op + (size_t)tq * 1024;
#pragma unroll
        for (int g = 0; g < 4; ++g) {
            u32x2 w; w.x = cvt_pk_bf16(o0[4 * g] * inv, o0[4 * g + 1] * inv); w.y = cvt_pk_bf16(o0[4 * g + 2] * inv, o0[4 * g + 3] * inv);
            *(u32x2*)(orow + 8 * g + 4 * half) = w;
            w.x = cvt_pk_bf16(o1[4 * g] * inv, o1[4 * g + 1] * inv); w.y = cvt_pk_bf16(o1[4 * g + 2] * inv, o1[4 * g + 3] * inv);
            *(u32x2*)(orow + 32 + 8 * g + 4 * half) = w;
        }
    }
}
__device__ __forceinline__ void phase_attn(const KP& p, LAS unsigned char* lds, int vb, int nvb, int kinds) {
    const bf16_t* P = (const bf16_t*)(p.ws + OFF_BIG);
    const bf16_t* Qm = (const bf16_t*)(p.ws + OFF_QM); const bf16_t* Km = (const bf16_t*)(p.ws + OFF_KM); const bf16_t* Vm = (const bf16_t*)(p.out + OO_VM);
    const float* cum = (const float*)(p.ws + OFF_CUM);
    bf16_t* YS = (bf16_t*)(p.out + OO_YS);
    const int per = (kinds == 3) ? 128 : 64, nitems = 17 * per;
    for (int rnd = 0;; ++rnd) {
        const int idx = rnd * nvb + ((rnd & 1) ? (nvb - 1 - vb) : vb);
        if (rnd * nvb >= nitems) break;
        if (idx >= nitems) continue;
        const int qt = 16 - idx / per; const int rem = idx % per;
        int kind, bh;
        if (kinds == 3) { kind = rem & 1; bh = rem >> 1; } else { kind = (kinds == 2); bh = rem; }
        const int b = bh >> 2, h = bh & 3;
        if (kind == 0)
            attn_item<64, true>(lds, P + (size_t)b * TT * PN + PC_FQ + h * 64, PN, P + (size_t)b * TT * PN + PC_FK + h * 64, PN, P + (size_t)b * TT * PN + PC_FV + h * 64, PN,
                                cum + (size_t)bh * TT, nullptr, 0.125f * LOG2E, YS + (size_t)b * TT * 1024 + h * 64, qt);
        else
            attn_item<96, false>(lds, Qm + (size_t)b * TT * 384 + h * 96, 384, Km + (size_t)b * TT * 384 + h * 96, 384, Vm + (size_t)b * TT * 256 + h * 64, 256,
                                 nullptr, (const float*)(p.ws + OFF_ROPE), 0.10206207261596577f * LOG2E, YS + (size_t)b * TT * 1024 + 256 + h * 64, qt);
    }
    __syncthreads();
}

constexpr int NPL = 16, NPH = 2 + 2 * NPL;

template <int ph>
__device__ __forceinline__ void run_phase(const KP& p, LAS unsigned char* lds) {
    const int G = ogdim(), c = obid();
    char* ws = p.ws;
    int kind = -1, l = 0;
    int s = -1;
    if (ph == 0) { if (EN_MASK & 1) phase_prep(p, lds); return; }
    if (ph == NPH - 1) { phase_rmsnorm(p, p.inp(30), 3); return; }
    l = (ph - 1) / NPL; s = (ph - 1) % NPL;
    const char* W = ws + OFF_W + (size_t)l * W_LAYER;
    pg8::Sched S;
    const void* gA = nullptr; const void* gB = nullptr; int gK = 0, lda = 0, ldb = 0, half = 0; float alpha = 0.f;
    switch (s) {
    case 0: phase_rmsnorm(p, p.inp(2) + l * DM, l == 0 ? 2 : 0); return;
    case 3: phase_rmsnorm(p, p.inp(5) + l * DM, 1); return;
    case 13: phase_rmsnorm(p, p.inp(27) + l * DM, 0); return;
    case 1: kind = 0; gA = ws + OFF_UN; gB = W + W_WI1; break;
    case 14: kind = 0; gA = ws + OFF_UN; gB = W + W_WI2; break;
    case 2: kind = 1; gA = ws + OFF_BIG; gB = W + W_WO1; gK = FF; lda = FF; ldb = FF; alpha = 0.5f; break;
    case 15: kind = 1; gA = ws + OFF_BIG; gB = W + W_WO2; gK = FF; lda = FF; ldb = FF; alpha = 0.5f; break;
    case 12: kind = 1; gA = ws + OFF_MERGED; gB = W + W_WOUT; gK = DM; lda = DM; ldb = DM; alpha = 1.0f; break;
    case 4: kind = 2; break;
    case 5: {
        phase_mla_pre(p, l);
        phase_fox_cum(p, l);
        if (c < 64) { if (EN_MASK & 2) lru_item(p, l, lds, c); }
        else if (EN_MASK & 4) for (int pr = c - 64; pr < NB * 4 * 33; pr += G - 64) gdn_pre_pair(p, l, lds, pr);
        return; }
    case 6: kind = 3; break;
    case 7: if (EN_MASK & 8) phase_attn(p, lds, c, G, 2); return;
    case 8: kind = 4; half = 0; break;
    case 10: kind = 4; half = 1; break;
    case 9: kind = 5; half = 0; break;
    case 11: kind = 5; half = 1; break;
    default: return;
    }
    if (!(EN_MASK & 32)) return;
    if (!((GK_MASK >> kind) & 1)) return;
    switch (kind) {
    case 0: if ((GK_MASK >> 0) & 1) { S.init(NT / 256, 2 * FF / 256, G, c, 0, gA, DM, gB, DM); pg8::EpiSwiglu E{(bf16_t*)(ws + OFF_BIG)}; pg8::gemm_phase(lds, DM, DM, DM, S, E); break; }
    case 1: if ((GK_MASK >> 1) & 1) { S.init(NT / 256, DM / 256, G, c, 0, gA, lda, gB, ldb); pg8::EpiResid E{(float*)(ws + OFF_H), alpha}; pg8::gemm_phase(lds, gK, lda, ldb, S, E); break; }
    case 2: if ((GK_MASK >> 2) & 1) { S.init(NT / 256, PN / 256, G, c, 0, ws + OFF_UN, DM, W + W_WIN, DM); pg8::EpiBf16 E{(bf16_t*)(ws + OFF_BIG), PN, 0}; pg8::gemm_phase(lds, DM, DM, DM, S, E); break; }
    case 3: if ((GK_MASK >> 3) & 1) {
              if (c < 64) { if (EN_MASK & 16) gdn_scan_item(p, l, lds, c); }
              else { S.init(NT / 256, 4, G - 64, c - 64, 0, ws + OFF_AMLA, 384, W + W_WUP, 384);
                  pg8::EpiMlaUp E{(bf16_t*)(ws + OFF_QM), (bf16_t*)(ws + OFF_KM), (bf16_t*)(p.out + OO_VM)}; pg8::gemm_phase(lds, 384, 384, 384, S, E);
                  __syncthreads();
                  if (EN_MASK & 8) phase_attn(p, lds, c - 64, G - 64, 1); }
              break; }
    case 4: if ((GK_MASK >> 4) & 1) { S.init(HR / 256, 16, G, c, 1, p.out + OO_YS + (size_t)half * HR * 1024 * 2, 1024, W + W_WB, 256);
              pg8::EpiBf16 E{(bf16_t*)(ws + OFF_BIG), 1024, 1}; pg8::gemm_phase(lds, 256, 1024, 256, S, E); break; }
    case 5: if ((GK_MASK >> 5) & 1) { S.init(HR / 256, 16, G, c, 0, ws + OFF_UN + (size_t)half * HR * DM * 2, DM, W + W_WG, DM);
              pg8::EpiGate E{(bf16_t*)(ws + OFF_MERGED), (const bf16_t*)(ws + OFF_BIG), p.inp(24) + (size_t)l * 4 * DM, half * HR}; pg8::gemm_phase(lds, DM, DM, DM, S, E); break; }
    default: break;
    }
}

template <int PH>
__device__ __forceinline__ void run_all(const KP& p, LAS unsigned char* lds) {
    if constexpr (PH < NPH) {
        run_phase<PH>(p, lds);
        if constexpr (PH >= 1 && PH < NPH - 1 && ((REP_MASK >> ((PH - 1) % NPL)) & 1)) { cg::this_grid().sync(); run_phase<PH>(p, lds); }
        if constexpr (PH + 1 < NPH) cg::this_grid().sync();
        run_all<PH + 1>(p, lds);
    }
}
__global__ void __launch_bounds__(NTHR, 2) mega_kernel(KPA pa) {
    extern __shared__ __attribute__((aligned(16))) unsigned char smem[];
    LAS unsigned char* lds = (LAS unsigned char*)smem;
    KP p;
#pragma unroll
    for (int i = 0; i < 31; ++i) p.in[i] = pa.in[i];
    p.ws = pa.ws; p.out = pa.out; p.lo = 0; p.hi = 0;
    run_all<0>(p, lds);
}

extern "C" void kernel_launch(void* const* d_in, const int* in_sizes, int n_in, void* d_out, int out_size, void* d_ws, size_t ws_size, hipStream_t stream) {
    static int grid = 0;
    if (grid == 0) {
        if (n_in != 31 || ws_size < WS_END) { fprintf(stderr, "kernel_launch: unexpected n_in %d / ws %zu (need %zu)\n", n_in, ws_size, (size_t)WS_END); grid = -1; return; }
        int dev = 0, cus = 0, per_cu = 0;
        hipGetDevice(&dev); hipDeviceGetAttribute(&cus, hipDeviceAttributeMultiprocessorCount, dev);
        if (hipFuncSetAttribute((const void*)mega_kernel, hipFuncAttributeMaxDynamicSharedMemorySize, LDS_BYTES) != hipSuccess) { fprintf(stderr, "kernel_launch: hipFuncSetAttribute failed\n"); grid = -1; return; }
        if (hipOccupancyMaxActiveBlocksPerMultiprocessor(&per_cu, (const void*)mega_kernel, NTHR, LDS_BYTES) != hipSuccess || per_cu < 1) { fprintf(stderr, "kernel_launch: occupancy query says %d\n", per_cu); per_cu = 1; }
        (void)hipGetLastError();
        grid = cus;
    }
    if (grid < 0) return;
    KPA a; memset(&a, 0, sizeof(a));
    for (int i = 0; i < 31; ++i) a.in[i] = (const float*)d_in[i];
    a.ws = (char*)d_ws; a.out = (char*)d_out;
    a.lo = 0; a.hi = NPH;
    void* args[] = {&a};
    hipError_t e = hipLaunchCooperativeKernel((const void*)mega_kernel, dim3(grid), dim3(NTHR), args, LDS_BYTES, stream);
    if (e != hipSuccess) fprintf(stderr, "cooperative launch failed: %s (grid %d)\n", hipGetErrorString(e), grid);
}
```

Baseline: 12.01 ms.

## Fold RMSNorm into GEMM epilogues via atomic row sum-of-squares and pre-scaled weights

The standalone RMSNorm phases are removed. Each residual epilogue now writes a bf16 copy of the residual and atomically adds a fixed-point per-row sum of squares. Downstream GEMMs read the unnormalised bf16 residual and apply rstd in their epilogues, with the norm gains folded into the weights. This cuts three grid syncs and full activation passes per layer. It also writes attention V transposed and permuted straight from the projection epilogues, parallelises the FoX cumulative sum per block, and uses fast exp2. The costs are atomics, scattered transposed stores, and bf16 rounding of the residual before normalisation.

Measured after the change: 11.13 ms. -7.3%, faster.

```diff
diff --git a/kernel.hip b/kernel.hip
--- a/kernel.hip
+++ b/kernel.hip
@@ -4,6 +4,9 @@
 #include <cstring>
 namespace cg = cooperative_groups;
 
+#ifndef SUBREP
+#define SUBREP 0
+#endif
 #ifndef REP_MASK
 #define REP_MASK 0
 #endif
@@ -37,8 +40,10 @@
 constexpr size_t OFF_H = 0, OFF_W = OFF_H + (size_t)NT * DM * 4, OFF_UN = OFF_W + 2 * W_LAYER, OFF_BIG = OFF_UN + (size_t)NT * DM * 2,
                  OFF_REST = OFF_BIG + (size_t)NT * FF * 2;
 constexpr size_t OFF_AMLA = OFF_REST, OFF_QM = OFF_AMLA + (size_t)NT * 384 * 2, OFF_KM = OFF_QM + (size_t)NT * 384 * 2,
-                 OFF_CUM = OFF_KM + (size_t)NT * 384 * 2, OFF_ROPE = OFF_CUM + (size_t)NB * 4 * TT * 4, WS_END = OFF_ROPE + (size_t)TT * 32 * 4;
+                 OFF_CUM = OFF_KM + (size_t)NT * 384 * 2, OFF_ROPE = OFF_CUM + (size_t)NB * 4 * TT * 4, OFF_SS = OFF_ROPE + (size_t)TT * 32 * 4, WS_END = OFF_SS + (size_t)NT * 6 * 8;
 constexpr size_t OFF_MERGED = OFF_REST;
+constexpr size_t OFF_VTF = OFF_BIG + (size_t)NT * PN * 2;
+static_assert(OFF_VTF + (size_t)NT * 256 * 2 <= OFF_REST, "vtf");
 static_assert(WS_END <= (1ull << 30), "workspace");
 constexpr size_t OO_YS = 0, OO_VM = OO_YS + (size_t)NT * 1024 * 2, OO_GW = OO_VM + (size_t)NT * 256 * 2,
                  OO_GU = OO_GW + (size_t)NB * 4 * 66 * 4096 * 2, OO_END = OO_GU + (size_t)NB * 4 * 66 * 4096 * 2;
@@ -183,53 +188,88 @@
 }
 
 typedef f32x4 Acc[2][2][4][2];
-
+typedef unsigned long long ssq_t;
+__device__ __forceinline__ float rstd_of(ssq_t q) { return rsqrtf((float)q * (1.0f / (1048576.0f * DM)) + EPS); }
+__device__ __forceinline__ ssq_t ssq_fix(float sq) { return (ssq_t)(sq * 1048576.0f + 0.5f); }
 struct EpiSwiglu {
     static constexpr bool PERM = true;
-    bf16_t* O;
+    bf16_t* O; const ssq_t* SS;
     __device__ __forceinline__ void operator()(const Acc& acc, const Unit& u, int wr, int wc, int fr, int fq) const {
         const int row0 = u.pm * BM + wr * 64 + fr, col0 = u.pn * 128 + wc * 32 + 8 * fq;
+        ssq_t ssv[8];
+#pragma unroll
+        for (int i = 0; i < 8; ++i) ssv[i] = SS[row0 + (i >> 2) * HALF + (i & 3) * 16];
 #pragma unroll
         for (int ai = 0; ai < 2; ++ai)
 #pragma unroll
             for (int m = 0; m < 4; ++m) {
-                const f32x4 g0 = acc[ai][0][m][0], g1 = acc[ai][0][m][1], u0 = acc[ai][1][m][0], u1 = acc[ai][1][m][1];
+                const int r = row0 + ai * HALF + m * 16; const float rs = rstd_of(ssv[ai * 4 + m]);
+                const f32x4 g0 = acc[ai][0][m][0] * rs, g1 = acc[ai][0][m][1] * rs, u0 = acc[ai][1][m][0] * rs, u1 = acc[ai][1][m][1] * rs;
                 u32x4 w;
                 w.x = cvt_pk_bf16(siluf_(g0[0]) * u0[0], siluf_(g0[1]) * u0[1]); w.y = cvt_pk_bf16(siluf_(g0[2]) * u0[2], siluf_(g0[3]) * u0[3]);
                 w.z = cvt_pk_bf16(siluf_(g1[0]) * u1[0], siluf_(g1[1]) * u1[1]); w.w = cvt_pk_bf16(siluf_(g1[2]) * u1[2], siluf_(g1[3]) * u1[3]);
-                *(u32x4*)(O + (size_t)(row0 + ai * HALF + m * 16) * FF + col0) = w;
+                *(u32x4*)(O + (size_t)r * FF + col0) = w;
             }
     }
 };
 struct EpiResid {
     static constexpr bool PERM = false;
-    float* H; float alpha;
+    float* H; float alpha; bf16_t* HB; ssq_t* SS;
     __device__ __forceinline__ void operator()(const Acc& acc, const Unit& u, int wr, int wc, int fr, int fq) const {
         const int row0 = u.pm * BM + wr * 64 + fr, col0 = u.pn * BM + wc * 32 + 4 * fq;
 #pragma unroll
-        for (int ai = 0; ai < 2; ++ai)
-#pragma unroll
-            for (int m = 0; m < 4; ++m) { float* rowp = H + (size_t)(row0 + ai * HALF + m * 16) * DM + col0;
+        for (int ai = 0; ai < 2; ++ai) {
+            f32x4 hv[4][2][2];
+#pragma unroll
+            for (int m = 0; m < 4; ++m) { const float* rowp = H + (size_t)(row0 + ai * HALF + m * 16) * DM + col0;
 #pragma unroll
                 for (int bj = 0; bj < 2; ++bj)
 #pragma unroll
-                    for (int n = 0; n < 2; ++n) { f32x4 v = *(f32x4*)(rowp + bj * HALF + n * 16); v += acc[ai][bj][m][n] * alpha; *(f32x4*)(rowp + bj * HALF + n * 16) = v; } }
+                    for (int n = 0; n < 2; ++n) hv[m][bj][n] = *(const f32x4*)(rowp + bj * HALF + n * 16); }
+#pragma unroll
+            for (int m = 0; m < 4; ++m) { const size_t r = (size_t)(row0 + ai * HALF + m * 16); float* rowp = H + r * DM + col0; bf16_t* hbp = HB + r * DM + col0; float sq = 0.f;
+#pragma unroll
+                for (int bj = 0; bj < 2; ++bj)
+#pragma unroll
+                    for (int n = 0; n < 2; ++n) { const f32x4 v = hv[m][bj][n] + acc[ai][bj][m][n] * alpha; *(f32x4*)(rowp + bj * HALF + n * 16) = v;
+                        sq += (v[0] * v[0] + v[1] * v[1]) + (v[2] * v[2] + v[3] * v[3]);
+                        u32x2 w; w.x = cvt_pk_bf16(v[0], v[1]); w.y = cvt_pk_bf16(v[2], v[3]); *(u32x2*)(hbp + bj * HALF + n * 16) = w; }
+                sq += __shfl_xor(sq, 16); sq += __shfl_xor(sq, 32);
+                if (fq == 0) __hip_atomic_fetch_add(SS + r, ssq_fix(sq), __ATOMIC_RELAXED, __HIP_MEMORY_SCOPE_AGENT); }
+        }
     }
 };
 struct EpiBf16 {
     static constexpr bool PERM = true;
-    bf16_t* O; int ldc; int ymode;
+    bf16_t* O; int ldc; int ymode; bf16_t* vt; const ssq_t* SS;
     __device__ __forceinline__ void operator()(const Acc& acc, const Unit& u, int wr, int wc, int fr, int fq) const {
         const int row0 = u.pm * BM + wr * 64 + fr;
+        if (vt != nullptr && u.pn == 2) {
+#pragma unroll
+            for (int ai = 0; ai < 2; ++ai)
+#pragma unroll
+                for (int m = 0; m < 4; ++m) { const int r = row0 + ai * HALF + m * 16; const int b = r / TT, t = r - b * TT;
+                    const int pt = (t & ~15) + 8 * ((t >> 2) & 1) + 4 * ((t >> 3) & 1) + (t & 3); const float rs = rstd_of(SS[r]);
+#pragma unroll
+                    for (int bj = 0; bj < 2; ++bj) { const int c = bj * HALF + wc * 32 + 8 * fq; bf16_t* dst = vt + ((size_t)(b * 4 + (c >> 6)) * 64 + (c & 63)) * TT + pt;
+#pragma unroll
+                        for (int n = 0; n < 2; ++n)
+#pragma unroll
+                            for (int e = 0; e < 4; ++e) dst[(size_t)(4 * n + e) * TT] = f2bf(acc[ai][bj][m][n][e] * rs); } }
+            return;
+        }
         bf16_t* base = O; int colt = u.pn * BM;
         if (ymode) { base += (size_t)(u.pn >> 2) * HR * 1024; colt = (u.pn & 3) * BM; }
         const int col0 = colt + wc * 32 + 8 * fq;
+        ssq_t ssv[8];
+#pragma unroll
+        for (int i = 0; i < 8; ++i) ssv[i] = SS ? SS[row0 + (i >> 2) * HALF + (i & 3) * 16] : 0ull;
 #pragma unroll
         for (int ai = 0; ai < 2; ++ai)
 #pragma unroll
-            for (int m = 0; m < 4; ++m) { bf16_t* rowp = base + (size_t)(row0 + ai * HALF + m * 16) * ldc + col0;
-#pragma unroll
-                for (int bj = 0; bj < 2; ++bj) { const f32x4 v0 = acc[ai][bj][m][0], v1 = acc[ai][bj][m][1];
+            for (int m = 0; m < 4; ++m) { const int r = row0 + ai * HALF + m * 16; bf16_t* rowp = base + (size_t)r * ldc + col0; const float rs = SS ? rstd_of(ssv[ai * 4 + m]) : 1.0f;
+#pragma unroll
+                for (int bj = 0; bj < 2; ++bj) { const f32x4 v0 = acc[ai][bj][m][0] * rs, v1 = acc[ai][bj][m][1] * rs;
                     u32x4 w; w.x = cvt_pk_bf16(v0[0], v0[1]); w.y = cvt_pk_bf16(v0[2], v0[3]); w.z = cvt_pk_bf16(v1[0], v1[1]); w.w = cvt_pk_bf16(v1[2], v1[3]);
                     *(u32x4*)(rowp + bj * HALF) = w; } }
     }
@@ -255,40 +295,61 @@
                 }
             } else {
                 const int cc = (g32 - 12) * 32, hh = cc >> 7, w_ = cc & 127;
-                bf16_t* dst; int ld;
-                if (w_ < 64) { dst = Km + hh * 96 + w_; ld = 384; } else { dst = Vm + hh * 64 + (w_ - 64); ld = 256; }
-#pragma unroll
-                for (int ai = 0; ai < 2; ++ai)
-#pragma unroll
-                    for (int m = 0; m < 4; ++m) { const size_t r = (size_t)(row0 + ai * HALF + m * 16);
-#pragma unroll
-                        for (int n = 0; n < 2; ++n) { const f32x4 v = acc[ai][bj][m][n]; u32x2 w; w.x = cvt_pk_bf16(v[0], v[1]); w.y = cvt_pk_bf16(v[2], v[3]);
-                            *(u32x2*)(dst + r * ld + n * 16 + 4 * fq) = w; } }
+                if (w_ < 64) {
+                    bf16_t* dst = Km + hh * 96 + w_;
+#pragma unroll
+                    for (int ai = 0; ai < 2; ++ai)
+#pragma unroll
+                        for (int m = 0; m < 4; ++m) { const size_t r = (size_t)(row0 + ai * HALF + m * 16);
+#pragma unroll
+                            for (int n = 0; n < 2; ++n) { const f32x4 v = acc[ai][bj][m][n]; u32x2 w; w.x = cvt_pk_bf16(v[0], v[1]); w.y = cvt_pk_bf16(v[2], v[3]);
+                                *(u32x2*)(dst + r * 384 + n * 16 + 4 * fq) = w; } }
+                } else {
+#pragma unroll
+                    for (int ai = 0; ai < 2; ++ai)
+#pragma unroll
+                        for (int m = 0; m < 4; ++m) { const int r = row0 + ai * HALF + m * 16; const int b = r / TT, t = r - b * TT;
+                            const int pt = (t & ~15) + 8 * ((t >> 2) & 1) + 4 * ((t >> 3) & 1) + (t & 3);
+                            bf16_t* dst = Vm + ((size_t)(b * 4 + hh) * 64 + (w_ - 64) + 4 * fq) * TT + pt;
+#pragma unroll
+                            for (int n = 0; n < 2; ++n)
+#pragma unroll
+                                for (int e = 0; e < 4; ++e) dst[(size_t)(16 * n + e) * TT] = f2bf(acc[ai][bj][m][n][e]); }
+                }
             }
         }
     }
 };
 struct EpiGate {
     static constexpr bool PERM = false;
-    bf16_t* Mg; const bf16_t* Y; const float* bg; int rowoff;
+    bf16_t* Mg; const bf16_t* Y; const float* bg; int rowoff; const ssq_t* SS;
     __device__ __forceinline__ void operator()(const Acc& acc, const Unit& u, int wr, int wc, int fr, int fq) const {
         const int row0 = u.pm * BM + wr * 64 + fr, colr = u.pn * 64 + wc * 16 + 4 * fq;
         f32x4 bv[4];
 #pragma unroll
         for (int g = 0; g < 4; ++g) bv[g] = *(const f32x4*)(bg + g * 1024 + colr);
-#pragma unroll
-        for (int ai = 0; ai < 2; ++ai)
-#pragma unroll
-            for (int m = 0; m < 4; ++m) { const int rl = row0 + ai * HALF + m * 16;
+        ssq_t ssv[8];
+#pragma unroll
+        for (int i = 0; i < 8; ++i) ssv[i] = SS[rowoff + row0 + (i >> 2) * HALF + (i & 3) * 16];
+#pragma unroll
+        for (int ai = 0; ai < 2; ++ai) {
+            u32x2 yv[4][4];
+#pragma unroll
+            for (int m = 0; m < 4; ++m)
+#pragma unroll
+                for (int g = 0; g < 4; ++g) yv[m][g] = *(const u32x2*)(Y + ((size_t)g * HR + row0 + ai * HALF + m * 16) * 1024 + colr);
+#pragma unroll
+            for (int m = 0; m < 4; ++m) { const int rl = row0 + ai * HALF + m * 16; const float rs = rstd_of(ssv[ai * 4 + m]);
                 f32x4 s = (f32x4){0.f, 0.f, 0.f, 0.f};
 #pragma unroll
                 for (int bj = 0; bj < 2; ++bj)
 #pragma unroll
-                    for (int n = 0; n < 2; ++n) { const int g = 2 * bj + n; const f32x4 a = acc[ai][bj][m][n] + bv[g];
-                        const u32x2 y = *(const u32x2*)(Y + ((size_t)g * HR + rl) * 1024 + colr);
+                    for (int n = 0; n < 2; ++n) { const int g = 2 * bj + n; const f32x4 a = acc[ai][bj][m][n] * rs + bv[g];
+                        const u32x2 y = yv[m][g];
                         s[0] += sigmoidf_(a[0]) * bflo(y.x); s[1] += sigmoidf_(a[1]) * bfhi(y.x); s[2] += sigmoidf_(a[2]) * bflo(y.y); s[3] += sigmoidf_(a[3]) * bfhi(y.y); }
                 u32x2 w; w.x = cvt_pk_bf16(s[0], s[1]); w.y = cvt_pk_bf16(s[2], s[3]);
                 *(u32x2*)(Mg + (size_t)(rowoff + rl) * 1024 + colr) = w; }
+        }
     }
 };
 }
@@ -303,11 +364,11 @@
 }
 template <int job>
 __device__ __forceinline__ float wfetch(const KP& p, int l, int n, int k) {
-    if constexpr (job == 0 || job == 2) { const int pn = n >> 8, bj = (n >> 7) & 1, c = n & 127; const float* s = (job == 0 ? p.inp(3) : p.inp(28)) + (size_t)l * 1024 * 5632; return s[(size_t)k * 5632 + bj * FF + pn * 128 + c]; }
+    if constexpr (job == 0 || job == 2) { const int pn = n >> 8, bj = (n >> 7) & 1, c = n & 127; const float* s = (job == 0 ? p.inp(3) : p.inp(28)) + (size_t)l * 1024 * 5632; return s[(size_t)k * 5632 + bj * FF + pn * 128 + c] * (job == 0 ? p.inp(2) : p.inp(27))[l * DM + k]; }
     else if constexpr (job == 1 || job == 3) { const float* s = (job == 1 ? p.inp(4) : p.inp(29)) + (size_t)l * FF * 1024; return s[(size_t)k * 1024 + n]; }
-    else if constexpr (job == 4) { const int o = win_map(n); return o < 0 ? 0.f : p.inp(6)[(size_t)l * 1024 * 2412 + (size_t)k * 2412 + o]; }
+    else if constexpr (job == 4) { const int o = win_map(n); return o < 0 ? 0.f : p.inp(6)[(size_t)l * 1024 * 2412 + (size_t)k * 2412 + o] * p.inp(5)[l * DM + k]; }
     else if constexpr (job == 5) { const int pn = n >> 8, bj = (n >> 7) & 1, wc = (n >> 5) & 3, nn = (n >> 4) & 1, fq = (n >> 2) & 3, j = n & 3; const int g = 2 * bj + nn, col = 64 * pn + 16 * wc + 4 * fq + j;
-              return p.inp(23)[((size_t)(l * 4 + g) * 1024 + k) * 1024 + col]; }
+              return p.inp(23)[((size_t)(l * 4 + g) * 1024 + k) * 1024 + col] * p.inp(5)[l * DM + k]; }
     else if constexpr (job == 6) { const int g = n >> 10, col = n & 1023; return p.inp(25)[((size_t)(l * 4 + g) * 256 + k) * 1024 + col]; }
     else if constexpr (job == 7) return p.inp(26)[(size_t)l * 1024 * 1024 + (size_t)k * 1024 + n];
     else {
@@ -354,10 +415,10 @@
 
 __device__ __forceinline__ void phase_rmsnorm(const KP& p, const float* g, int mode) {
     const int tid = otid(), wid = tid >> 6, lane = tid & 63;
-    float* H = (float*)(p.ws + OFF_H); bf16_t* UN = (bf16_t*)(p.ws + OFF_UN);
+    float* H = (float*)(p.ws + OFF_H); bf16_t* HB = (bf16_t*)(p.ws + OFF_UN); pg8::ssq_t* SS = (pg8::ssq_t*)(p.ws + OFF_SS);
     f32x4 gv[4];
 #pragma unroll
-    for (int i = 0; i < 4; ++i) gv[i] = *(const f32x4*)(g + i * 256 + lane * 4);
+    for (int i = 0; i < 4; ++i) gv[i] = (mode == 3) ? *(const f32x4*)(g + i * 256 + lane * 4) : (f32x4){0.f, 0.f, 0.f, 0.f};
     for (int row = obid() * 8 + wid; row < NT; row += ogdim() * 8) {
         const int b = row / TT, t = row % TT;
         if (mode == 3 && t < 128) continue;
@@ -365,7 +426,8 @@
         if (mode == 2) {
             const float* src = t < PADL ? nullptr : (t < 128 ? p.inp(1) + (size_t)(t - PADL) * DM : p.inp(0) + ((size_t)b * 4096 + (t - 128)) * DM);
 #pragma unroll
-            for (int i = 0; i < 4; ++i) { v[i] = src ? *(const f32x4*)(src + i * 256 + lane * 4) : (f32x4){0.f, 0.f, 0.f, 0.f}; *(f32x4*)(H + (size_t)row * DM + i * 256 + lane * 4) = v[i]; }
+            for (int i = 0; i < 4; ++i) { v[i] = src ? *(const f32x4*)(src + i * 256 + lane * 4) : (f32x4){0.f, 0.f, 0.f, 0.f}; *(f32x4*)(H + (size_t)row * DM + i * 256 + lane * 4) = v[i];
+                u32x2 w; w.x = cvt_pk_bf16(v[i][0], v[i][1]); w.y = cvt_pk_bf16(v[i][2], v[i][3]); *(u32x2*)(HB + (size_t)row * DM + i * 256 + lane * 4) = w; }
         } else {
 #pragma unroll
             for (int i = 0; i < 4; ++i) v[i] = *(const f32x4*)(H + (size_t)row * DM + i * 256 + lane * 4);
@@ -374,16 +436,12 @@
 #pragma unroll
         for (int i = 0; i < 4; ++i) ss += v[i][0] * v[i][0] + v[i][1] * v[i][1] + v[i][2] * v[i][2] + v[i][3] * v[i][3];
         ss = wave_sum(ss);
-        float rstd = rsqrtf(ss * (1.0f / DM) + EPS);
-        if (mode == 1 && t < PADL) rstd = 0.f;
-        if (mode == 3) {
+        if (mode == 2) { if (lane < 6) SS[(size_t)lane * NT + row] = lane == 0 ? pg8::ssq_fix(ss) : 0ull; }
+        else {
+            const float rstd = rsqrtf(ss * (1.0f / DM) + EPS);
             float* o = (float*)p.out + ((size_t)b * 4096 + (t - 128)) * DM;
 #pragma unroll
             for (int i = 0; i < 4; ++i) *(f32x4*)(o + i * 256 + lane * 4) = v[i] * rstd * gv[i];
-        } else {
-#pragma unroll
-            for (int i = 0; i < 4; ++i) { const f32x4 y = v[i] * rstd * gv[i]; u32x2 w; w.x = cvt_pk_bf16(y[0], y[1]); w.y = cvt_pk_bf16(y[2], y[3]);
-                *(u32x2*)(UN + (size_t)row * DM + i * 256 + lane * 4) = w; }
         }
     }
 }
@@ -413,24 +471,29 @@
         }
     }
 }
-__device__ __forceinline__ void phase_fox_cum(const KP& p, int l) {
+__device__ __forceinline__ void fox_cum_item(const KP& p, int l, LAS unsigned char* lds, int bh) {
     const int tid = otid(), wid = tid >> 6, lane = tid & 63;
-    const int gw = obid() * 8 + wid;
-    if (gw >= NB * 4) return;
-    const int b = gw >> 2, h = gw & 3;
-    const bf16_t* P = (const bf16_t*)(p.ws + OFF_BIG); float* cum = (float*)(p.ws + OFF_CUM) + (size_t)gw * TT;
+    const int b = bh >> 2, h = bh & 3;
+    const bf16_t* P = (const bf16_t*)(p.ws + OFF_BIG) + (size_t)b * TT * PN + PC_FF + h; float* cum = (float*)(p.ws + OFF_CUM) + (size_t)bh * TT;
     const float bf = p.inp(7)[l * 4 + h];
-    float carry = 0.f;
-    for (int t0 = 0; t0 < TT; t0 += 64) {
-        const int t = t0 + lane;
-        float v = 0.f;
-        if (t >= PADL) { const float x = bf2f(P[((size_t)b * TT + t) * PN + PC_FF + h]) + bf; v = fminf(x, 0.f) - log1pf(expf(-fabsf(x))); }
-#pragma unroll
-        for (int o = 1; o < 64; o <<= 1) { const float u = __shfl_up(v, o); if (lane >= o) v += u; }
-        v += carry;
-        cum[t] = v * LOG2E;
-        carry = __shfl(v, 63);
-    }
+    LAS float* wtot = (LAS float*)lds;
+    float v[9]; float run = 0.f;
+#pragma unroll
+    for (int e = 0; e < 9; ++e) { const int t = tid * 9 + e; float x = 0.f;
+        if (t >= PADL && t < TT) { const float z = bf2f(P[(size_t)t * PN]) + bf; x = fminf(z, 0.f) - log1pf(expf(-fabsf(z))); }
+        run += x; v[e] = run; }
+    float inc = run;
+#pragma unroll
+    for (int o = 1; o < 64; o <<= 1) { const float u = __shfl_up(inc, o); if (lane >= o) inc += u; }
+    __syncthreads();
+    if (lane == 63) wtot[wid] = inc;
+    __syncthreads();
+    float off = inc - run;
+#pragma unroll
+    for (int w = 0; w < 8; ++w) if (w < wid) off += wtot[w];
+#pragma unroll
+    for (int e = 0; e < 9; ++e) { const int t = tid * 9 + e; if (t < TT) cum[t] = (off + v[e]) * LOG2E; }
+    __syncthreads();
 }
 
 constexpr int GS = 72;
@@ -712,14 +775,12 @@
     __syncthreads();
 }
 
+__device__ __forceinline__ int vt_pos(int t) { return (t & ~15) + 8 * ((t >> 2) & 1) + 4 * ((t >> 3) & 1) + (t & 3); }
 template <int DK, bool FOX>
-__device__ __forceinline__ void attn_item(LAS unsigned char* lds, const bf16_t* Qp, int ldq, const bf16_t* Kp, int ldk, const bf16_t* Vp, int ldv,
+__device__ __forceinline__ void attn_item(LAS unsigned char* lds, const bf16_t* Qp, int ldq, const bf16_t* Kp, int ldk, const bf16_t* Vp  ,
                           const float* cum2, const float* rope, float c1, bf16_t* Op, int qt) {
-    constexpr int KST = DK + 8, NDS = DK / 16, KPIECES = 64 * DK / 8;
+    constexpr int KST = DK + 8, NDS = DK / 16, KPIECES = 64 * DK / 8, BUFB = 64 * KST * 2 + 64 * 72 * 2 + 256;
     const int tid = otid(), wid = tid >> 6, lane = tid & 63, qi = lane & 31, half = lane >> 5;
-    LAS bf16_t* Ks = (LAS bf16_t*)lds;
-    LAS bf16_t* Vt = Ks + 64 * KST;
-    LAS float* Cs = (LAS float*)(Vt + 64 * 72);
     const int q0 = qt * 256 + wid * 32, tq = q0 + qi;
     const bool wact = q0 < TT;
     bf16x8 qf[NDS];
@@ -746,28 +807,28 @@
     const int jw = (q0 + 31) >> 6;
     u32x4 kr0, kr1, vr; float cr = 0.f;
     const int kkey0 = tid / (DK / 8), kseg0 = tid % (DK / 8), kkey1 = (tid + 512) / (DK / 8), kseg1 = (tid + 512) % (DK / 8);
-    const int vkey = tid >> 3, vseg = tid & 7;
-    const int vpos = (vkey & ~15) + 8 * ((vkey >> 2) & 1) + 4 * ((vkey >> 3) & 1) + (vkey & 3);
+    const int vd = tid >> 3, vseg = tid & 7;
 #define ATT_PREFETCH(j) do { const size_t kb_ = (size_t)(j) * 64; \
         kr0 = *(const u32x4*)(Kp + (kb_ + kkey0) * ldk + kseg0 * 8); \
         if (KPIECES > 512 && tid + 512 < KPIECES) kr1 = *(const u32x4*)(Kp + (kb_ + kkey1) * ldk + kseg1 * 8); \
-        vr = *(const u32x4*)(Vp + (kb_ + vkey) * ldv + vseg * 8); \
+        vr = *(const u32x4*)(Vp + (size_t)vd * TT + kb_ + vseg * 8); \
         if (FOX && tid < 64) cr = cum2[kb_ + tid]; } while (0)
+#define ATT_WRITE(buf) do { LAS bf16_t* Ks_ = (LAS bf16_t*)(lds + (buf) * BUFB); LAS bf16_t* Vt_ = Ks_ + 64 * KST; \
+        *(LAS u32x4*)(Ks_ + kkey0 * KST + kseg0 * 8) = kr0; \
+        if (KPIECES > 512 && tid + 512 < KPIECES) *(LAS u32x4*)(Ks_ + kkey1 * KST + kseg1 * 8) = kr1; \
+        *(LAS u32x4*)(Vt_ + vd * 72 + vseg * 8) = vr; \
+        if (FOX && tid < 64) ((LAS float*)(Vt_ + 64 * 72))[tid] = cr; } while (0)
     kr1 = (u32x4){0u, 0u, 0u, 0u};
+    __syncthreads();
     ATT_PREFETCH(1);
+    ATT_WRITE(1);
+    if (2 <= jmax) ATT_PREFETCH(2);
+    __syncthreads();
     for (int j = 1; j <= jmax; ++j) {
-        __syncthreads();
-        *(LAS u32x4*)(Ks + kkey0 * KST + kseg0 * 8) = kr0;
-        if (KPIECES > 512 && tid + 512 < KPIECES) *(LAS u32x4*)(Ks + kkey1 * KST + kseg1 * 8) = kr1;
-        {
-            const unsigned w[4] = {vr.x, vr.y, vr.z, vr.w};
-#pragma unroll
-            for (int e = 0; e < 4; ++e) { Vt[(vseg * 8 + 2 * e) * 72 + vpos] = (bf16_t)(w[e] & 0xffffu); Vt[(vseg * 8 + 2 * e + 1) * 72 + vpos] = (bf16_t)(w[e] >> 16); }
-        }
-        if (FOX && tid < 64) Cs[tid] = cr;
-        __syncthreads();
-        if (j + 1 <= jmax) ATT_PREFETCH(j + 1);
+        if (j + 1 <= jmax) ATT_WRITE((j + 1) & 1);
+        if (j + 2 <= jmax) ATT_PREFETCH(j + 2);
         if (wact && j <= jw) {
+            const LAS bf16_t* Ks = (const LAS bf16_t*)(lds + (j & 1) * BUFB); const LAS bf16_t* Vt = Ks + 64 * KST; const LAS float* Cs = (const LAS float*)(Vt + 64 * 72);
             f32x16 s0, s1;
 #pragma unroll
             for (int r = 0; r < 16; ++r) { s0[r] = 0.f; s1[r] = 0.f; }
@@ -794,10 +855,10 @@
                     s0[r] = x0; s1[r] = x1; mx = fmaxf(mx, fmaxf(x0, x1)); }
             }
             mx = fmaxf(mx, __shfl_xor(mx, 32));
-            const float mnew = fmaxf(mrow, mx), alpha = exp2f(mrow - mnew);
+            const float mnew = fmaxf(mrow, mx), alpha = __builtin_amdgcn_exp2f(mrow - mnew);
             float rs = 0.f;
 #pragma unroll
-            for (int r = 0; r < 16; ++r) { s0[r] = exp2f(s0[r] - mnew); s1[r] = exp2f(s1[r] - mnew); rs += s0[r] + s1[r]; }
+            for (int r = 0; r < 16; ++r) { s0[r] = __builtin_amdgcn_exp2f(s0[r] - mnew); s1[r] = __builtin_amdgcn_exp2f(s1[r] - mnew); rs += s0[r] + s1[r]; }
             rs += __shfl_xor(rs, 32);
             lrow = lrow * alpha + rs; mrow = mnew;
 #pragma unroll
@@ -817,8 +878,10 @@
                 o1 = __builtin_amdgcn_mfma_f32_32x32x16_bf16(v1, pf, o1, 0, 0, 0);
             }
         }
+        __syncthreads();
     }
 #undef ATT_PREFETCH
+#undef ATT_WRITE
     if (tq < TT) {
         const float inv = (tq >= PADL && lrow > 0.f) ? 1.0f / lrow : 0.f;
         bf16_t* orow = Op + (size_t)tq * 1024;
@@ -833,7 +896,8 @@
 }
 __device__ __forceinline__ void phase_attn(const KP& p, LAS unsigned char* lds, int vb, int nvb, int kinds) {
     const bf16_t* P = (const bf16_t*)(p.ws + OFF_BIG);
-    const bf16_t* Qm = (const bf16_t*)(p.ws + OFF_QM); const bf16_t* Km = (const bf16_t*)(p.ws + OFF_KM); const bf16_t* Vm = (const bf16_t*)(p.out + OO_VM);
+    const bf16_t* Qm = (const bf16_t*)(p.ws + OFF_QM); const bf16_t* Km = (const bf16_t*)(p.ws + OFF_KM);
+    const bf16_t* VTM = (const bf16_t*)(p.out + OO_VM); const bf16_t* VTF = (const bf16_t*)(p.ws + OFF_VTF);
     const float* cum = (const float*)(p.ws + OFF_CUM);
     bf16_t* YS = (bf16_t*)(p.out + OO_YS);
     const int per = (kinds == 3) ? 128 : 64, nitems = 17 * per;
@@ -846,16 +910,16 @@
         if (kinds == 3) { kind = rem & 1; bh = rem >> 1; } else { kind = (kinds == 2); bh = rem; }
         const int b = bh >> 2, h = bh & 3;
         if (kind == 0)
-            attn_item<64, true>(lds, P + (size_t)b * TT * PN + PC_FQ + h * 64, PN, P + (size_t)b * TT * PN + PC_FK + h * 64, PN, P + (size_t)b * TT * PN + PC_FV + h * 64, PN,
+            attn_item<64, true>(lds, P + (size_t)b * TT * PN + PC_FQ + h * 64, PN, P + (size_t)b * TT * PN + PC_FK + h * 64, PN, VTF + (size_t)bh * 64 * TT,
                                 cum + (size_t)bh * TT, nullptr, 0.125f * LOG2E, YS + (size_t)b * TT * 1024 + h * 64, qt);
         else
-            attn_item<96, false>(lds, Qm + (size_t)b * TT * 384 + h * 96, 384, Km + (size_t)b * TT * 384 + h * 96, 384, Vm + (size_t)b * TT * 256 + h * 64, 256,
+            attn_item<96, false>(lds, Qm + (size_t)b * TT * 384 + h * 96, 384, Km + (size_t)b * TT * 384 + h * 96, 384, VTM + (size_t)bh * 64 * TT,
                                  nullptr, (const float*)(p.ws + OFF_ROPE), 0.10206207261596577f * LOG2E, YS + (size_t)b * TT * 1024 + 256 + h * 64, qt);
     }
     __syncthreads();
 }
 
-constexpr int NPL = 16, NPH = 2 + 2 * NPL;
+constexpr int NPL = 13, NPH = 2 + 2 * NPL;
 
 template <int ph>
 __device__ __forceinline__ void run_phase(const KP& p, LAS unsigned char* lds) {
@@ -863,42 +927,42 @@
     char* ws = p.ws;
     int kind = -1, l = 0;
     int s = -1;
-    if (ph == 0) { if (EN_MASK & 1) phase_prep(p, lds); return; }
+    if (ph == 0) { if (EN_MASK & 1) phase_prep(p, lds); phase_rmsnorm(p, nullptr, 2); return; }
     if (ph == NPH - 1) { phase_rmsnorm(p, p.inp(30), 3); return; }
     l = (ph - 1) / NPL; s = (ph - 1) % NPL;
     const char* W = ws + OFF_W + (size_t)l * W_LAYER;
+    pg8::ssq_t* SSb = (pg8::ssq_t*)(ws + OFF_SS);
+    const pg8::ssq_t* SS = SSb + (size_t)NT * ((s == 0) ? 3 * l : (s == 11) ? 3 * l + 2 : 3 * l + 1);
+    pg8::ssq_t* SSw = SSb + (size_t)NT * ((s == 1) ? 3 * l + 1 : (s == 10) ? 3 * l + 2 : (3 * l + 3) % 6);
     pg8::Sched S;
     const void* gA = nullptr; const void* gB = nullptr; int gK = 0, lda = 0, ldb = 0, half = 0; float alpha = 0.f;
     switch (s) {
-    case 0: phase_rmsnorm(p, p.inp(2) + l * DM, l == 0 ? 2 : 0); return;
-    case 3: phase_rmsnorm(p, p.inp(5) + l * DM, 1); return;
-    case 13: phase_rmsnorm(p, p.inp(27) + l * DM, 0); return;
-    case 1: kind = 0; gA = ws + OFF_UN; gB = W + W_WI1; break;
-    case 14: kind = 0; gA = ws + OFF_UN; gB = W + W_WI2; break;
-    case 2: kind = 1; gA = ws + OFF_BIG; gB = W + W_WO1; gK = FF; lda = FF; ldb = FF; alpha = 0.5f; break;
-    case 15: kind = 1; gA = ws + OFF_BIG; gB = W + W_WO2; gK = FF; lda = FF; ldb = FF; alpha = 0.5f; break;
-    case 12: kind = 1; gA = ws + OFF_MERGED; gB = W + W_WOUT; gK = DM; lda = DM; ldb = DM; alpha = 1.0f; break;
-    case 4: kind = 2; break;
-    case 5: {
+    case 0: kind = 0; gA = ws + OFF_UN; gB = W + W_WI1; break;
+    case 11: kind = 0; gA = ws + OFF_UN; gB = W + W_WI2; break;
+    case 1: kind = 1; gA = ws + OFF_BIG; gB = W + W_WO1; gK = FF; lda = FF; ldb = FF; alpha = 0.5f; break;
+    case 12: kind = 1; gA = ws + OFF_BIG; gB = W + W_WO2; gK = FF; lda = FF; ldb = FF; alpha = 0.5f; break;
+    case 10: kind = 1; gA = ws + OFF_MERGED; gB = W + W_WOUT; gK = DM; lda = DM; ldb = DM; alpha = 1.0f; break;
+    case 2: kind = 2; break;
+    case 3: {
         phase_mla_pre(p, l);
-        phase_fox_cum(p, l);
+        if (c >= 128 && c < 192) fox_cum_item(p, l, lds, c - 128);
         if (c < 64) { if (EN_MASK & 2) lru_item(p, l, lds, c); }
-        else if (EN_MASK & 4) for (int pr = c - 64; pr < NB * 4 * 33; pr += G - 64) gdn_pre_pair(p, l, lds, pr);
+        else if (EN_MASK & 4) { for (int pr = c - 64; pr < NB * 4 * 33; pr += G - 64) gdn_pre_pair(p, l, lds, pr); }
         return; }
-    case 6: kind = 3; break;
-    case 7: if (EN_MASK & 8) phase_attn(p, lds, c, G, 2); return;
-    case 8: kind = 4; half = 0; break;
-    case 10: kind = 4; half = 1; break;
-    case 9: kind = 5; half = 0; break;
-    case 11: kind = 5; half = 1; break;
+    case 4: kind = 3; break;
+    case 5: if (EN_MASK & 8) phase_attn(p, lds, c, G, 2); return;
+    case 6: kind = 4; half = 0; break;
+    case 8: kind = 4; half = 1; break;
+    case 7: kind = 5; half = 0; break;
+    case 9: kind = 5; half = 1; break;
     default: return;
     }
     if (!(EN_MASK & 32)) return;
     if (!((GK_MASK >> kind) & 1)) return;
     switch (kind) {
-    case 0: if ((GK_MASK >> 0) & 1) { S.init(NT / 256, 2 * FF / 256, G, c, 0, gA, DM, gB, DM); pg8::EpiSwiglu E{(bf16_t*)(ws + OFF_BIG)}; pg8::gemm_phase(lds, DM, DM, DM, S, E); break; }
-    case 1: if ((GK_MASK >> 1) & 1) { S.init(NT / 256, DM / 256, G, c, 0, gA, lda, gB, ldb); pg8::EpiResid E{(float*)(ws + OFF_H), alpha}; pg8::gemm_phase(lds, gK, lda, ldb, S, E); break; }
-    case 2: if ((GK_MASK >> 2) & 1) { S.init(NT / 256, PN / 256, G, c, 0, ws + OFF_UN, DM, W + W_WIN, DM); pg8::EpiBf16 E{(bf16_t*)(ws + OFF_BIG), PN, 0}; pg8::gemm_phase(lds, DM, DM, DM, S, E); break; }
+    case 0: if ((GK_MASK >> 0) & 1) { S.init(NT / 256, 2 * FF / 256, G, c, 0, gA, DM, gB, DM); pg8::EpiSwiglu E{(bf16_t*)(ws + OFF_BIG), SS}; pg8::gemm_phase(lds, DM, DM, DM, S, E); break; }
+    case 1: if ((GK_MASK >> 1) & 1) { S.init(NT / 256, DM / 256, G, c, 0, gA, lda, gB, ldb); pg8::EpiResid E{(float*)(ws + OFF_H), alpha, (bf16_t*)(ws + OFF_UN), SSw}; pg8::gemm_phase(lds, gK, lda, ldb, S, E); break; }
+    case 2: if ((GK_MASK >> 2) & 1) { S.init(NT / 256, PN / 256, G, c, 0, ws + OFF_UN, DM, W + W_WIN, DM); pg8::EpiBf16 E{(bf16_t*)(ws + OFF_BIG), PN, 0, (bf16_t*)(ws + OFF_VTF), SS}; pg8::gemm_phase(lds, DM, DM, DM, S, E); break; }
     case 3: if ((GK_MASK >> 3) & 1) {
               if (c < 64) { if (EN_MASK & 16) gdn_scan_item(p, l, lds, c); }
               else { S.init(NT / 256, 4, G - 64, c - 64, 0, ws + OFF_AMLA, 384, W + W_WUP, 384);
@@ -907,9 +971,9 @@
                   if (EN_MASK & 8) phase_attn(p, lds, c - 64, G - 64, 1); }
               break; }
     case 4: if ((GK_MASK >> 4) & 1) { S.init(HR / 256, 16, G, c, 1, p.out + OO_YS + (size_t)half * HR * 1024 * 2, 1024, W + W_WB, 256);
-              pg8::EpiBf16 E{(bf16_t*)(ws + OFF_BIG), 1024, 1}; pg8::gemm_phase(lds, 256, 1024, 256, S, E); break; }
+              pg8::EpiBf16 E{(bf16_t*)(ws + OFF_BIG), 1024, 1, nullptr, nullptr}; pg8::gemm_phase(lds, 256, 1024, 256, S, E); break; }
     case 5: if ((GK_MASK >> 5) & 1) { S.init(HR / 256, 16, G, c, 0, ws + OFF_UN + (size_t)half * HR * DM * 2, DM, W + W_WG, DM);
-              pg8::EpiGate E{(bf16_t*)(ws + OFF_MERGED), (const bf16_t*)(ws + OFF_BIG), p.inp(24) + (size_t)l * 4 * DM, half * HR}; pg8::gemm_phase(lds, DM, DM, DM, S, E); break; }
+              pg8::EpiGate E{(bf16_t*)(ws + OFF_MERGED), (const bf16_t*)(ws + OFF_BIG), p.inp(24) + (size_t)l * 4 * DM, half * HR, SS}; pg8::gemm_phase(lds, DM, DM, DM, S, E); break; }
     default: break;
     }
 }
```
